# Optimization experiments

Measured on AMD Instinct MI355X. Metric: run time of the kernel, lower is better.

Reference implementation:

```python
"""Hybrid chunk-causal encoder trunk: DEPTH layers, each with parallel head groups (Hymba-style).

Each layer:
  h = RMSNorm(x)
  one combined input projection h @ w_in -> columns partitioned into
    group A (chunked gMLP spatial gating, 4 groups x 128 ch): u, v
    group B (differential attention, 4 heads): q (2 x 64 per head), k (2 x 64), v (128)
  A: u*(W_s RMSNorm(v) + b), W_s is 128x128 per group, block-lower-triangular at CHUNK granularity
  B: (softmax(q1 k1^T) - lambda softmax(q2 k2^T)) v, QK-norm, NoPE, chunk-causal mask, 128-query blocks
  per-group output RMSNorm, concat over groups, one output projection, residual add
  h = RMSNorm(x); gated MLP with causal depthwise conv (width 3) on the gate branch; residual add

Inputs: x (BATCH, SEQ, D_MODEL) float32 plus per-layer parameters stacked on a leading DEPTH axis.
Output: (BATCH, SEQ, D_MODEL).
"""
import math
import jax, jax.numpy as jnp
from jax import lax

D_MODEL = 1024
BATCH = 16
SEQ = 2048
DEPTH = 4

CHUNK = 64
MIX_WIDTH = D_MODEL
A_WIDTH = MIX_WIDTH // 2
B_WIDTH = MIX_WIDTH - A_WIDTH
A_HEADS = 4
A_HEAD_DIM = A_WIDTH // A_HEADS
SPATIAL_CHUNK = 128
DIFF_HEADS = 4
DIFF_HEAD_DIM = B_WIDTH // (2 * DIFF_HEADS)
Q_BLOCK = 128
D_FF = 2816
CONV_WIDTH = 3
EPS = 1e-6
IN_WIDTH = 2 * A_WIDTH + 3 * B_WIDTH


def rms_norm(x, w):
    xf = x.astype(jnp.float32)
    y = xf * lax.rsqrt(jnp.mean(xf * xf, axis=-1, keepdims=True) + EPS)
    return (y * w.astype(jnp.float32)).astype(x.dtype)


def chunk_causal_mask(q_pos, k_pos):
    return (k_pos[None, :] // CHUNK) <= (q_pos[:, None] // CHUNK)


def spatial_gating_unit(u, v, v_norm_w, w_s, b_s):
    bsz, seq, heads, dh = v.shape
    v = rms_norm(v, v_norm_w)
    n_chunks = seq // SPATIAL_CHUNK
    pos = jnp.arange(SPATIAL_CHUNK)
    mask = chunk_causal_mask(pos, pos)
    w = jnp.where(mask[None], w_s, jnp.zeros_like(w_s)).astype(v.dtype)
    vc = v.reshape(bsz, n_chunks, SPATIAL_CHUNK, heads, dh)
    mixed = jnp.einsum('hij,bnjhd->bnihd', w, vc) + b_s.T.astype(v.dtype)[None, None, :, :, None]
    return u * mixed.reshape(bsz, seq, heads, dh)


def diff_attention(q, k, v, lam):
    seq = q.shape[1]
    scale = DIFF_HEAD_DIM ** -0.5
    outs = []
    for qb in range(seq // Q_BLOCK):
        start, end = qb * Q_BLOCK, (qb + 1) * Q_BLOCK
        q_blk = q[:, start:end].astype(jnp.float32)
        k_blk = k[:, :end].astype(jnp.float32)
        s = jnp.einsum('bihcd,bjhcd->bhcij', q_blk, k_blk) * scale
        mask = chunk_causal_mask(jnp.arange(start, end), jnp.arange(end))
        s = jnp.where(mask, s, -jnp.inf)
        p = jax.nn.softmax(s, axis=-1)
        a = p[:, :, 0] - lam * p[:, :, 1]
        outs.append(jnp.einsum('bhij,bjhe->bihe', a, v[:, :end].astype(jnp.float32)))
    return jnp.concatenate(outs, axis=1).astype(v.dtype)


def causal_depthwise_conv(g, w, b):
    seq = g.shape[1]
    gp = jnp.pad(g, ((0, 0), (CONV_WIDTH - 1, 0), (0, 0)))
    out = b.astype(g.dtype)
    for tap in range(CONV_WIDTH):
        out = out + w[tap].astype(g.dtype) * gp[:, tap:tap + seq]
    return out


def hybrid_layer(x, layer_idx, norm_attn_w, w_in, gmlp_v_norm_w, spatial_w, spatial_b,
                 gmlp_out_norm_w, q_norm_w, k_norm_w, lambda_q1, lambda_k1, lambda_q2,
                 lambda_k2, diff_out_norm_w, w_out, norm_ffn_w, w_gate, w_up, conv_w,
                 conv_b, w_down):
    bsz, seq, _ = x.shape
    h = rms_norm(x, norm_attn_w)
    proj = h @ w_in
    splits = [A_WIDTH, 2 * A_WIDTH, 2 * A_WIDTH + B_WIDTH, 2 * A_WIDTH + 2 * B_WIDTH]
    a_u, a_v, b_q, b_k, b_v = jnp.split(proj, splits, axis=-1)

    a_u = jax.nn.gelu(a_u, approximate=False).reshape(bsz, seq, A_HEADS, A_HEAD_DIM)
    a_v = jax.nn.gelu(a_v, approximate=False).reshape(bsz, seq, A_HEADS, A_HEAD_DIM)
    a_out = spatial_gating_unit(a_u, a_v, gmlp_v_norm_w, spatial_w, spatial_b)
    a_out = rms_norm(a_out, gmlp_out_norm_w).reshape(bsz, seq, A_WIDTH)

    q = rms_norm(b_q.reshape(bsz, seq, DIFF_HEADS, 2, DIFF_HEAD_DIM), q_norm_w)
    k = rms_norm(b_k.reshape(bsz, seq, DIFF_HEADS, 2, DIFF_HEAD_DIM), k_norm_w)
    v = b_v.reshape(bsz, seq, DIFF_HEADS, 2 * DIFF_HEAD_DIM)
    lambda_init = 0.8 - 0.6 * math.exp(-0.3 * (layer_idx + 1))
    lam = (jnp.exp(jnp.sum(lambda_q1.astype(jnp.float32) * lambda_k1.astype(jnp.float32)))
           - jnp.exp(jnp.sum(lambda_q2.astype(jnp.float32) * lambda_k2.astype(jnp.float32)))
           + lambda_init)
    o = diff_attention(q, k, v, lam)
    b_out = (rms_norm(o, diff_out_norm_w) * (1.0 - lambda_init)).reshape(bsz, seq, B_WIDTH)

    x = x + jnp.concatenate([a_out, b_out], axis=-1) @ w_out

    h = rms_norm(x, norm_ffn_w)
    g = causal_depthwise_conv(h @ w_gate, conv_w, conv_b)
    f = jax.nn.silu(g) * (h @ w_up)
    return x + f @ w_down


def setup_inputs(seed: int = 0) -> dict:
    key = jax.random.key(seed)
    ks = jax.random.split(key, 20)
    f32 = jnp.float32
    L = DEPTH
    res_scale = (2 * DEPTH) ** -0.5

    def nrm(k, shape, scale):
        return jax.random.normal(k, shape, f32) * scale

    return {
        "x": nrm(ks[0], (BATCH, SEQ, D_MODEL), 1.0),
        "norm_attn_w": 1.0 + nrm(ks[1], (L, D_MODEL), 0.02),
        "w_in": nrm(ks[2], (L, D_MODEL, IN_WIDTH), D_MODEL ** -0.5),
        "gmlp_v_norm_w": 1.0 + nrm(ks[3], (L, A_HEADS, A_HEAD_DIM), 0.02),
        "spatial_w": nrm(ks[4], (L, A_HEADS, SPATIAL_CHUNK, SPATIAL_CHUNK), SPATIAL_CHUNK ** -0.5),
        "spatial_b": 1.0 + nrm(ks[5], (L, A_HEADS, SPATIAL_CHUNK), 0.02),
        "gmlp_out_norm_w": 1.0 + nrm(ks[6], (L, A_HEADS, A_HEAD_DIM), 0.02),
        "q_norm_w": 1.0 + nrm(ks[7], (L, DIFF_HEAD_DIM), 0.02),
        "k_norm_w": 1.0 + nrm(ks[8], (L, DIFF_HEAD_DIM), 0.02),
        "lambda_q1": nrm(ks[9], (L, DIFF_HEAD_DIM), 0.1),
        "lambda_k1": nrm(ks[10], (L, DIFF_HEAD_DIM), 0.1),
        "lambda_q2": nrm(ks[11], (L, DIFF_HEAD_DIM), 0.1),
        "lambda_k2": nrm(ks[12], (L, DIFF_HEAD_DIM), 0.1),
        "diff_out_norm_w": 1.0 + nrm(ks[13], (L, 2 * DIFF_HEAD_DIM), 0.02),
        "w_out": nrm(ks[14], (L, MIX_WIDTH, D_MODEL), MIX_WIDTH ** -0.5 * res_scale),
        "norm_ffn_w": 1.0 + nrm(ks[15], (L, D_MODEL), 0.02),
        "w_gate": nrm(ks[16], (L, D_MODEL, D_FF), D_MODEL ** -0.5),
        "w_up": nrm(ks[17], (L, D_MODEL, D_FF), D_MODEL ** -0.5),
        "conv_w": nrm(ks[18], (L, CONV_WIDTH, D_FF), CONV_WIDTH ** -0.5),
        "conv_b": nrm(jax.random.fold_in(ks[18], 1), (L, D_FF), 0.02),
        "w_down": nrm(ks[19], (L, D_FF, D_MODEL), D_FF ** -0.5 * res_scale),
    }


def reference(x, norm_attn_w, w_in, gmlp_v_norm_w, spatial_w, spatial_b, gmlp_out_norm_w,
              q_norm_w, k_norm_w, lambda_q1, lambda_k1, lambda_q2, lambda_k2,
              diff_out_norm_w, w_out, norm_ffn_w, w_gate, w_up, conv_w, conv_b, w_down):
    for layer in range(DEPTH):
        x = hybrid_layer(
            x, layer, norm_attn_w[layer], w_in[layer], gmlp_v_norm_w[layer], spatial_w[layer],
            spatial_b[layer], gmlp_out_norm_w[layer], q_norm_w[layer], k_norm_w[layer],
            lambda_q1[layer], lambda_k1[layer], lambda_q2[layer], lambda_k2[layer],
            diff_out_norm_w[layer], w_out[layer], norm_ffn_w[layer], w_gate[layer], w_up[layer],
            conv_w[layer], conv_b[layer], w_down[layer])
    return x
```

## Files before the change

### kernel.hip

```cpp
#include <hip/hip_runtime.h>
#include <hip/hip_cooperative_groups.h>
#include <cstdio>
#include <cmath>
#include <cstring>

typedef unsigned short bf16_t;
#define DI __device__ __forceinline__

constexpr int T_TOK = 32768, DM = 1024, SEQ = 2048, DFF = 2816, INW = 2560, NLAYER = 4;
constexpr float EPS = 1e-6f;
constexpr float QSCALE = 0.125f * 1.4426950408889634f;

constexpr size_t MiB = 1024ull * 1024ull;
constexpr size_t OFF_XB = 0;
constexpr size_t OFF_R = 64 * MiB;
constexpr size_t OFF_U = OFF_R, OFF_Q = OFF_R + 32 * MiB, OFF_KB = OFF_R + 64 * MiB, OFF_GVT = OFF_R + 96 * MiB, OFF_VT = OFF_R + 128 * MiB, OFF_MIX = OFF_R + 160 * MiB;
constexpr size_t OFF_F = OFF_R, OFF_GB = OFF_R + 176 * MiB, OFF_PB = OFF_R + 188 * MiB, OFF_UB = OFF_R + 200 * MiB;
constexpr size_t OFF_W = 288 * MiB, W_STRIDE = 24 * MiB;
constexpr size_t WO_IN = 0, WO_OUT = 5 * MiB, WO_GU = 7 * MiB, WO_DN = 18 * MiB, WO_SP = 23 * MiB + 512 * 1024;
constexpr size_t OFF_SS1 = 384 * MiB, OFF_SS2 = OFF_SS1 + 128 * 1024, OFF_SSV = OFF_SS2 + 128 * 1024;
constexpr size_t OFF_BAR = 385 * MiB;
constexpr size_t OFF_TMP1 = 386 * MiB, OFF_TMP2 = 418 * MiB;

DI int tid_opaque() { int t = threadIdx.x; asm volatile("" : "+v"(t)); return t; }
DI float bf2f(bf16_t b) { return __uint_as_float(((unsigned)b) << 16); }
DI bf16_t f2bf(float f) { unsigned u = __float_as_uint(f); u += 0x7FFFu + ((u >> 16) & 1u); return (bf16_t)(u >> 16); }
DI float gelu_exact(float x) { return 0.5f * x * (1.0f + erff(x * 0.70710678118654752f)); }
DI int permpos16(int k) { return (k & 3) + 4 * (k >> 3) + 8 * ((k >> 2) & 1); }
DI float wave_sum(float v) { for (int o = 32; o >= 1; o >>= 1) v += __shfl_xor(v, o); return v; }

struct LayerP {
  const float *norm_attn_w, *w_in, *v_norm_w, *sp_w, *sp_b, *out_norm_w, *q_norm_w, *k_norm_w, *lq1, *lk1, *lq2, *lk2, *diff_norm_w, *w_out, *norm_ffn_w, *w_gate, *w_up, *conv_w, *conv_b, *w_down;
  float lambda_init, pad0;
};
struct Params {
  const float* x; float* out; unsigned char* ws;
  LayerP L[NLAYER];
};

DI float compute_lam(const LayerP& lp) {
  const int lane = threadIdx.x & 63;
  float a = lp.lq1[lane] * lp.lk1[lane], b = lp.lq2[lane] * lp.lk2[lane];
  a = wave_sum(a); b = wave_sum(b);
  return expf(a) - expf(b) + lp.lambda_init;
}

__global__ __launch_bounds__(256) void n_prep_x(const float* x, bf16_t* XB, float* SS) {
  const int row = blockIdx.x * 4 + (threadIdx.x >> 6), lane = threadIdx.x & 63;
  const float* xp = x + (size_t)row * DM; float s = 0.f;
  for (int c = lane; c < DM; c += 64) { float v = xp[c]; s += v * v; XB[(size_t)row * DM + c] = f2bf(v); }
  s = wave_sum(s); if (lane == 0) SS[row] = s;
}
__global__ __launch_bounds__(256) void n_rowss(const float* x, float* SS) {
  const int row = blockIdx.x * 4 + (threadIdx.x >> 6), lane = threadIdx.x & 63;
  const float* xp = x + (size_t)row * DM; float s = 0.f;
  for (int c = lane; c < DM; c += 64) { float v = xp[c]; s += v * v; }
  s = wave_sum(s); if (lane == 0) SS[row] = s;
}
__global__ __launch_bounds__(256) void n_gemm(const bf16_t* A, int lda, const float* W, int ldw, int col0, int K, const float* kscale, const float* rowss, float* C, int ldc) {
  __shared__ float sA[16][65]; __shared__ float sB[16][64];
  const int tid = threadIdx.x, tx = tid & 15, ty = tid >> 4, m0 = blockIdx.y * 64, n0 = blockIdx.x * 64;
  float acc[4][4];
#pragma unroll
  for (int i = 0; i < 4; ++i)
#pragma unroll
    for (int j = 0; j < 4; ++j) acc[i][j] = 0.f;
  for (int k0 = 0; k0 < K; k0 += 16) {
    { const int r = tid >> 2, kk = (tid & 3) * 4; const bf16_t* ap = A + (size_t)(m0 + r) * lda + k0 + kk;
#pragma unroll
      for (int i = 0; i < 4; ++i) sA[kk + i][r] = bf2f(ap[i]) * (kscale ? kscale[k0 + kk + i] : 1.f); }
    { const int kk = tid >> 4, n = (tid & 15) * 4; const float* wp = W + (size_t)(k0 + kk) * ldw + col0 + n0 + n;
#pragma unroll
      for (int i = 0; i < 4; ++i) sB[kk][n + i] = wp[i]; }
    __syncthreads();
#pragma unroll
    for (int kk = 0; kk < 16; ++kk) {
      float a[4], b[4];
#pragma unroll
      for (int i = 0; i < 4; ++i) { a[i] = sA[kk][ty * 4 + i]; b[i] = sB[kk][tx * 4 + i]; }
#pragma unroll
      for (int i = 0; i < 4; ++i)
#pragma unroll
        for (int j = 0; j < 4; ++j) acc[i][j] += a[i] * b[j];
    }
    __syncthreads();
  }
#pragma unroll
  for (int i = 0; i < 4; ++i) { const int row = m0 + ty * 4 + i; const float rs = rowss ? rsqrtf(rowss[row] * (1.0f / DM) + EPS) : 1.f;
#pragma unroll
    for (int j = 0; j < 4; ++j) C[(size_t)row * ldc + n0 + tx * 4 + j] = acc[i][j] * rs; }
}
__global__ __launch_bounds__(256) void n_postA(const float* TMP, int slice, bf16_t* U, bf16_t* Q, bf16_t* KB, bf16_t* GVT, bf16_t* VT, const float* qw, const float* kw) {
  const int gid = blockIdx.x * 256 + threadIdx.x, t = gid >> 2, g = gid & 3;
  const float* tp = TMP + (size_t)t * 256 + g * 64; const int cb = slice * 256 + g * 64;
  if (cb < 512) { for (int d = 0; d < 64; ++d) U[(size_t)t * 512 + cb + d] = f2bf(gelu_exact(tp[d])); }
  else if (cb < 1024) { for (int d = 0; d < 64; ++d) GVT[(size_t)(cb - 512 + d) * T_TOK + t] = f2bf(gelu_exact(tp[d])); }
  else if (cb < 2048) { const bool isq = cb < 1536; float ss = 0.f; for (int d = 0; d < 64; ++d) ss += tp[d] * tp[d];
    const float rs = rsqrtf(ss * (1.0f / 64.0f) + EPS) * (isq ? QSCALE : 1.0f); const float* w = isq ? qw : kw; bf16_t* o = isq ? Q + (size_t)t * 512 + (cb - 1024) : KB + (size_t)t * 512 + (cb - 1536);
    for (int d = 0; d < 64; ++d) o[d] = f2bf(tp[d] * rs * w[d]); }
  else { const int tp16 = (t & ~15) + permpos16(t & 15); for (int d = 0; d < 64; ++d) VT[(size_t)(cb - 2048 + d) * T_TOK + tp16] = f2bf(tp[d]); }
}
__global__ __launch_bounds__(256) void n_ssv(const bf16_t* GVT, float* SSV) {
  const int gid = blockIdx.x * 256 + threadIdx.x, t = gid & (T_TOK - 1), h = gid >> 15; float s = 0.f;
  for (int d = 0; d < 128; ++d) { const float v = bf2f(GVT[(size_t)(h * 128 + d) * T_TOK + t]); s += v * v; }
  SSV[t * 4 + h] = s;
}
__global__ __launch_bounds__(128) void n_spatial(const bf16_t* U, const bf16_t* GVT, const float* SSV, const float* spw, const float* spb, const float* vnw, const float* onw, bf16_t* MIX) {
  const int t = blockIdx.x, h = blockIdx.y, d = threadIdx.x, t0 = t & ~127, i = t & 127, jmax = (i < 64) ? 64 : 128;
  __shared__ float red[2];
  float acc = 0.f; const float* wr = spw + ((size_t)h * 128 + i) * 128; const bf16_t* gp = GVT + (size_t)(h * 128 + d) * T_TOK + t0;
  for (int j = 0; j < jmax; ++j) acc += wr[j] * bf2f(gp[j]) * rsqrtf(SSV[(t0 + j) * 4 + h] * (1.0f / 128.0f) + EPS);
  const float mixed = acc * vnw[h * 128 + d] + spb[h * 128 + i];
  const float o = bf2f(U[(size_t)t * 512 + h * 128 + d]) * mixed;
  float ss = wave_sum(o * o); if ((d & 63) == 0) red[d >> 6] = ss; __syncthreads(); ss = red[0] + red[1];
  MIX[(size_t)t * 1024 + h * 128 + d] = f2bf(o * rsqrtf(ss * (1.0f / 128.0f) + EPS) * onw[h * 128 + d]);
}
__global__ __launch_bounds__(128) void n_attn(const bf16_t* Q, const bf16_t* KB, const bf16_t* VT, bf16_t* MIX, LayerP lp) {
  const int t = blockIdx.x, h = blockIdx.y, tid = threadIdx.x, b = t >> 11, s = t & 2047, nk = ((s >> 6) + 1) * 64;
  __shared__ float sq[128]; __shared__ float p1[2048]; __shared__ float p2[2048]; __shared__ float red[4];
  const float lam = compute_lam(lp);
  sq[tid] = bf2f(Q[(size_t)t * 512 + h * 128 + tid]); __syncthreads();
  float l1 = 0.f, l2 = 0.f;
  for (int key = tid; key < nk; key += 128) { const bf16_t* kp = KB + (size_t)(b * 2048 + key) * 512 + h * 128; float s1 = 0.f, s2 = 0.f;
    for (int d = 0; d < 64; ++d) { s1 += sq[d] * bf2f(kp[d]); s2 += sq[64 + d] * bf2f(kp[64 + d]); }
    const float e1 = exp2f(s1), e2 = exp2f(s2); p1[key] = e1; p2[key] = e2; l1 += e1; l2 += e2; }
  l1 = wave_sum(l1); l2 = wave_sum(l2); if ((tid & 63) == 0) { red[(tid >> 6) * 2] = l1; red[(tid >> 6) * 2 + 1] = l2; } __syncthreads();
  l1 = red[0] + red[2]; l2 = red[1] + red[3]; __syncthreads();
  const bf16_t* vp = VT + (size_t)(h * 128 + tid) * T_TOK + b * 2048; float o1 = 0.f, o2 = 0.f;
  for (int key = 0; key < nk; ++key) { const float v = bf2f(vp[(key & ~15) + permpos16(key & 15)]); o1 += p1[key] * v; o2 += p2[key] * v; }
  const float o = o1 / l1 - lam * o2 / l2;
  float ss = wave_sum(o * o); if ((tid & 63) == 0) red[tid >> 6] = ss; __syncthreads(); ss = red[0] + red[1];
  MIX[(size_t)t * 1024 + 512 + h * 128 + tid] = f2bf(o * rsqrtf(ss * (1.0f / 128.0f) + EPS) * lp.diff_norm_w[tid] * (1.0f - lp.lambda_init));
}
__global__ __launch_bounds__(256) void n_resid(const float* TMP, int col0, const float* base, float* X, bf16_t* XB) {
  const size_t gid = (size_t)blockIdx.x * 256 + threadIdx.x; const int t = (int)(gid >> 8), c = (int)(gid & 255);
  const size_t o = (size_t)t * DM + col0 + c; const float v = base[o] + TMP[gid]; X[o] = v; XB[o] = f2bf(v);
}
__global__ __launch_bounds__(256) void n_postD(const float* G, const float* Up, int col0, const float* cw, const float* cb, bf16_t* F) {
  const size_t gid = (size_t)blockIdx.x * 256 + threadIdx.x; const int t = (int)(gid >> 8), c = (int)(gid & 255), s = t & 2047, cc = col0 + c;
  float g = cw[2 * DFF + cc] * G[gid] + cb[cc];
  if (s >= 1) g += cw[DFF + cc] * G[gid - 256];
  if (s >= 2) g += cw[cc] * G[gid - 512];
  const float f = g / (1.0f + expf(-g)) * Up[gid];
  F[(size_t)t * DFF + cc] = f2bf(f);
}


namespace pg8 {
#define PG8_LAS __attribute__((address_space(3)))
typedef unsigned short bf16_t;
typedef short bf16x8 __attribute__((ext_vector_type(8)));
typedef float f32x4 __attribute__((ext_vector_type(4)));
typedef unsigned u32x4 __attribute__((ext_vector_type(4)));
constexpr int BM = 256, BK = 64, HALF = 128, HTB = HALF * BK * 2  , STAGE_BYTES = 8 * HTB, NXCD = 8, WGM = 8;

__host__ __device__ __forceinline__ int lds_byte(int r, int c) { const int st = (r >> 4) * 2 + (c >> 5), rr = r & 15, cc = c & 31, ob = rr * 64 + cc * 2; return st * 1024 + (ob ^ (((ob >> 9) & 1) << 5)); }
__host__ __device__ __forceinline__ void stage_rc(int b, int& R, int& C) { const int st = b / 1024, sb = b % 1024, swz = sb ^ (((sb >> 9) & 1) << 5); R = (st >> 1) * 16 + swz / 64; C = (st & 1) * 32 + (swz % 64) / 2; }
__host__ __device__ __forceinline__ int perm32(int rho) { const int n = rho >> 4, i = rho & 15; return 8 * (i >> 2) + 4 * n + (i & 3); }

struct Unit { int pm, pn; };
struct Gemm { const bf16_t* A; const bf16_t* Bt; int M, N, K; };

struct StaticOrder {
    int nM, nN, nwg, G, c;
    __host__ __device__ void init(int M, int N, int G_, int c_) { nM = M / BM; nN = N / BM; nwg = nM * nN; G = G_; c = c_; }
    __host__ __device__ bool next(int i, Unit& u) const {
        const long L = (long)i * G + c; if (L >= nwg) return false;
        int wgid = (int)L; { const int q = nwg / NXCD, r = nwg % NXCD, xcd = wgid % NXCD, off = wgid / NXCD; wgid = (xcd < r ? xcd * (q + 1) : r * (q + 1) + (xcd - r) * q) + off; }
        const int nig = WGM * nN, gid = wgid / nig, fm = gid * WGM, gsz = (nM - fm) < WGM ? (nM - fm) : WGM;
        u.pm = fm + ((wgid % nig) % gsz); u.pn = (wgid % nig) / gsz; return true;
    }
    __device__ __forceinline__ void a_ready(const Unit&) const {}
    __device__ __forceinline__ void done(const Unit&) const {}
};
template <class Epi, class Sched>
__device__ __forceinline__ void gemm_phase(PG8_LAS unsigned char* lds, const Gemm g, const Sched& S, const Epi& E) {
    const int tid = tid_opaque(), wid = __builtin_amdgcn_readfirstlane(tid >> 6), lane = tid & 63, wr = wid >> 2, wc = wid & 3, fr = lane & 15, fq = lane >> 4;
    const int K = g.K, nt = K / BK;
    unsigned voffA[2], voffB[2];
#pragma unroll
    for (int i = 0; i < 2; ++i) { int R, C; stage_rc(tid * 16 + i * 8192, R, C); const int Rb = Epi::PERM ? ((R & ~31) + perm32(R & 31)) : R;
        voffA[i] = (unsigned)(R * K + C) * 2u; voffB[i] = (unsigned)(Rb * K + C) * 2u; }
    const size_t kstep = (size_t)(BK * 2);
    const size_t hstep = (size_t)HALF * K * 2;
    const size_t tstep = 2 * hstep;
    const unsigned ldsw = (unsigned)wid * 1024u;
    const int aoff = lds_byte(wr * 64 + fr, fq * 8), boff = lds_byte(wc * 32 + fr, fq * 8);
#define PG8_SA(b, h) (((b) * 2 + (h)) * HTB)
#define PG8_SB(b, h) ((4 + (b) * 2 + (h)) * HTB)
#define PG8_STAGE(bufoff, gbase, voff) do { _Pragma("unroll") for (int _i = 0; _i < 2; ++_i) \
        __builtin_amdgcn_global_load_lds((const unsigned*)((const char*)(gbase) + (voff)[_i]), (PG8_LAS unsigned*)(lds + (bufoff) + ldsw + _i * 8192), 16, 0, 0); } while (0)
#define PG8_LDA(dst, b, h) do { _Pragma("unroll") for (int m = 0; m < 4; ++m) _Pragma("unroll") for (int k = 0; k < 2; ++k) dst[m][k] = *(const PG8_LAS bf16x8*)(lds + PG8_SA(b, h) + aoff + m * 2048 + k * 1024); } while (0)
#define PG8_LDB(dst, b, h) do { _Pragma("unroll") for (int n = 0; n < 2; ++n) _Pragma("unroll") for (int k = 0; k < 2; ++k) dst[n][k] = *(const PG8_LAS bf16x8*)(lds + PG8_SB(b, h) + boff + n * 2048 + k * 1024); } while (0)
#define PG8_MMA(ai, bj, At, Bt) do { __builtin_amdgcn_s_setprio(1); _Pragma("unroll") for (int m = 0; m < 4; ++m) _Pragma("unroll") for (int n = 0; n < 2; ++n) _Pragma("unroll") for (int k = 0; k < 2; ++k) \
        acc[ai][bj][m][n] = __builtin_amdgcn_mfma_f32_16x16x32_bf16(Bt[n][k], At[m][k], acc[ai][bj][m][n], 0, 0, 0); __builtin_amdgcn_s_setprio(0); } while (0)
#define PG8_WAIT_V(n) asm volatile("s_waitcnt vmcnt(" #n ")" ::: "memory")
#define PG8_WAIT_L(n) asm volatile("s_waitcnt lgkmcnt(" #n ")" ::: "memory")
#define PG8_BAR __builtin_amdgcn_s_barrier()
#define PG8_SCHED __builtin_amdgcn_sched_barrier(0)
    Unit cur, nxt; int ui = 0;
    if (!S.next(0, cur)) return;
    f32x4 acc[2][2][4][2];
#pragma unroll
    for (int a = 0; a < 2; ++a)
#pragma unroll
        for (int b = 0; b < 2; ++b)
#pragma unroll
            for (int m = 0; m < 4; ++m)
#pragma unroll
                for (int n = 0; n < 2; ++n) acc[a][b][m][n] = (f32x4){0.f, 0.f, 0.f, 0.f};
    bf16x8 At[4][2], B0[2][2], B1[2][2];
    const char* cA = (const char*)g.A + (size_t)cur.pm * tstep; const char* cB = (const char*)g.Bt + (size_t)cur.pn * tstep;
    S.a_ready(cur);
    PG8_STAGE(PG8_SB(0, 0), cB, voffB); PG8_STAGE(PG8_SA(0, 0), cA, voffA); PG8_STAGE(PG8_SB(0, 1), cB + hstep, voffB); PG8_STAGE(PG8_SA(0, 1), cA + hstep, voffA);
    if (wr == 1) PG8_BAR;
    PG8_WAIT_V(4); PG8_BAR;
    PG8_STAGE(PG8_SB(1, 0), cB + kstep, voffB); PG8_STAGE(PG8_SA(1, 0), cA + kstep, voffA); PG8_STAGE(PG8_SB(1, 1), cB + hstep + kstep, voffB);
    PG8_WAIT_V(6); PG8_BAR;
    for (;;) {
        const bool has_next = S.next(ui + 1, nxt);
        const char* nA = has_next ? (const char*)g.A + (size_t)nxt.pm * tstep : cA; const char* nB = has_next ? (const char*)g.Bt + (size_t)nxt.pn * tstep : cB;
        for (int t = 0; t < nt; t += 2) {
            const bool last = (t == nt - 2);
            const char* a1 = cA + (size_t)(t + 1) * kstep;
            const char* a2 = last ? nA : cA + (size_t)(t + 2) * kstep; const char* b2 = last ? nB : cB + (size_t)(t + 2) * kstep;
            const char* a3 = a2 + kstep; const char* b3 = b2 + kstep;
            if (last && has_next) S.a_ready(nxt);
            PG8_LDB(B0, 0, 0); PG8_SCHED; PG8_LDA(At, 0, 0); PG8_STAGE(PG8_SA(1, 1), a1 + hstep, voffA);
            PG8_WAIT_L(8); PG8_BAR; PG8_WAIT_L(0); PG8_MMA(0, 0, At, B0); PG8_BAR; PG8_SCHED;
            PG8_LDB(B1, 0, 1); PG8_STAGE(PG8_SB(0, 0), b2, voffB);
            PG8_BAR; PG8_WAIT_L(0); PG8_MMA(0, 1, At, B1); PG8_BAR;
            PG8_LDA(At, 0, 1); PG8_STAGE(PG8_SA(0, 0), a2, voffA);
            PG8_BAR; PG8_WAIT_L(0); PG8_MMA(1, 0, At, B0); PG8_BAR; PG8_SCHED;
            PG8_STAGE(PG8_SB(0, 1), b2 + hstep, voffB);
            PG8_WAIT_V(6); PG8_BAR; PG8_MMA(1, 1, At, B1); PG8_BAR;
            PG8_LDB(B0, 1, 0); PG8_SCHED; PG8_LDA(At, 1, 0); PG8_STAGE(PG8_SA(0, 1), a2 + hstep, voffA);
            PG8_WAIT_L(8); PG8_BAR; PG8_WAIT_L(0); PG8_MMA(0, 0, At, B0); PG8_BAR; PG8_SCHED;
            PG8_LDB(B1, 1, 1); PG8_STAGE(PG8_SB(1, 0), b3, voffB);
            PG8_BAR; PG8_WAIT_L(0); PG8_MMA(0, 1, At, B1); PG8_BAR;
            PG8_LDA(At, 1, 1); PG8_STAGE(PG8_SA(1, 0), a3, voffA);
            PG8_BAR; PG8_WAIT_L(0); PG8_MMA(1, 0, At, B0); PG8_BAR; PG8_SCHED;
            PG8_STAGE(PG8_SB(1, 1), b3 + hstep, voffB);
            PG8_WAIT_V(6); PG8_BAR; PG8_MMA(1, 1, At, B1); PG8_BAR;
        }
        if constexpr (!Epi::AFTER_DRAIN) { E(acc, cur, wr, wc, fr, fq); if constexpr (Epi::TWICE) { asm volatile("" ::: "memory"); E(acc, cur, wr, wc, fr, fq); } S.done(cur); }
        if (!has_next) break;
#pragma unroll
        for (int a = 0; a < 2; ++a)
#pragma unroll
            for (int b = 0; b < 2; ++b)
#pragma unroll
                for (int m = 0; m < 4; ++m)
#pragma unroll
                    for (int n = 0; n < 2; ++n) acc[a][b][m][n] = (f32x4){0.f, 0.f, 0.f, 0.f};
        cur = nxt; cA = nA; cB = nB; ++ui;
    }
    PG8_WAIT_V(0);
    if (wr == 0) PG8_BAR;
    PG8_BAR;
    if constexpr (Epi::AFTER_DRAIN) { E.fused(acc, cur, wr, wc, fr, fq, lds, wid, lane); S.done(cur); }
#undef PG8_SA
#undef PG8_SB
#undef PG8_STAGE
#undef PG8_LDA
#undef PG8_LDB
#undef PG8_MMA
#undef PG8_WAIT_V
#undef PG8_WAIT_L
#undef PG8_BAR
#undef PG8_SCHED
}
}

namespace cg = cooperative_groups;
using pg8::f32x4; using pg8::bf16x8; using pg8::Unit;
typedef unsigned u32x2_t __attribute__((ext_vector_type(2)));
typedef unsigned u32x4_t __attribute__((ext_vector_type(4)));
typedef float f32x16 __attribute__((ext_vector_type(16)));
typedef float f32x2_t __attribute__((ext_vector_type(2)));
#define LAS PG8_LAS
constexpr int LDS_BYTES = 131072 + 16;
#ifndef EN_MASK
#define EN_MASK 0x7f
#endif
#ifndef PROBE_EPI_D
#define PROBE_EPI_D 0
#endif
#ifndef PROBE_SYNC
#define PROBE_SYNC 0
#endif
#ifndef PROBE_MASK
#define PROBE_MASK 0x00
#endif

DI unsigned pk2(float lo, float hi) { unsigned r; asm volatile("v_cvt_pk_bf16_f32 %0, %1, %2" : "=v"(r) : "v"(lo), "v"(hi)); return r; }
DI float bflo(unsigned w) { return __uint_as_float(w << 16); }
DI float bfhi(unsigned w) { return __uint_as_float(w & 0xffff0000u); }
DI float gelu1(float v) {
  const float av = fabsf(v), t = __builtin_amdgcn_rcpf(av * 0.2316418882f + 1.0f);
  float q = t * 0.5307027145f + (-0.7265760135f); q = q * t + 0.7107068705f; q = q * t + (-0.142248368f); q = q * t + 0.127414796f; q = q * t;
  const float e = __builtin_amdgcn_exp2f((v * v) * (-0.72134752044f));
  const float m = v * (q * e);
  return v < 0.f ? m : v - m;
}
DI float rs1024(float ss) { return rsqrtf(ss * (1.0f / 1024.0f) + EPS); }

struct MParams { const float* in[21]; float* out; unsigned char* ws; int ph_lo, ph_hi; };
struct LP {
  const float *norm_attn_w, *w_in, *v_norm_w, *sp_w, *sp_b, *out_norm_w, *q_norm_w, *k_norm_w, *lq1, *lk1, *lq2, *lk2, *diff_norm_w, *w_out, *norm_ffn_w, *w_gate, *w_up, *conv_w, *conv_b, *w_down;
  float lambda_init;
  const bf16_t *WinT, *WoutT, *WguT, *WdT, *Wsp;
};
DI LP make_lp(const MParams& p, int l) {
  LP L;
  L.norm_attn_w = p.in[1] + (size_t)l * DM; L.w_in = p.in[2] + (size_t)l * DM * INW; L.v_norm_w = p.in[3] + (size_t)l * 512; L.sp_w = p.in[4] + (size_t)l * 65536; L.sp_b = p.in[5] + (size_t)l * 512;
  L.out_norm_w = p.in[6] + (size_t)l * 512; L.q_norm_w = p.in[7] + (size_t)l * 64; L.k_norm_w = p.in[8] + (size_t)l * 64; L.lq1 = p.in[9] + (size_t)l * 64; L.lk1 = p.in[10] + (size_t)l * 64;
  L.lq2 = p.in[11] + (size_t)l * 64; L.lk2 = p.in[12] + (size_t)l * 64; L.diff_norm_w = p.in[13] + (size_t)l * 128; L.w_out = p.in[14] + (size_t)l * DM * DM; L.norm_ffn_w = p.in[15] + (size_t)l * DM;
  L.w_gate = p.in[16] + (size_t)l * DM * DFF; L.w_up = p.in[17] + (size_t)l * DM * DFF; L.conv_w = p.in[18] + (size_t)l * 3 * DFF; L.conv_b = p.in[19] + (size_t)l * DFF; L.w_down = p.in[20] + (size_t)l * DFF * DM;
  L.lambda_init = 0.8f - 0.6f * expf(-0.3f * (float)(l + 1));
  const unsigned char* wb = p.ws + OFF_W + (size_t)l * W_STRIDE;
  L.WinT = (const bf16_t*)(wb + WO_IN); L.WoutT = (const bf16_t*)(wb + WO_OUT); L.WguT = (const bf16_t*)(wb + WO_GU); L.WdT = (const bf16_t*)(wb + WO_DN); L.Wsp = (const bf16_t*)(wb + WO_SP);
  return L;
}
DI float lam_of(const LP& lp) {
  const int lane = threadIdx.x & 63;
  float a = lp.lq1[lane] * lp.lk1[lane], b = lp.lq2[lane] * lp.lk2[lane];
  a = wave_sum(a); b = wave_sum(b);
  return expf(a) - expf(b) + lp.lambda_init;
}

DI void conv_item(bf16_t* dst, int K, int row, int kg, const float* src, int ld, int col, const float* ks) {
  float v[32];
#pragma unroll
  for (int i = 0; i < 32; ++i) v[i] = src[(size_t)(kg * 32 + i) * ld + col];
  if (ks) {
#pragma unroll
    for (int i = 0; i < 32; i += 4) { const f32x4 s = *(const f32x4*)(ks + kg * 32 + i); v[i] *= s[0]; v[i + 1] *= s[1]; v[i + 2] *= s[2]; v[i + 3] *= s[3]; }
  }
  u32x4_t* d = (u32x4_t*)(dst + (size_t)row * K + kg * 32);
#pragma unroll
  for (int i = 0; i < 4; ++i) { u32x4_t w; w.x = pk2(v[8 * i], v[8 * i + 1]); w.y = pk2(v[8 * i + 2], v[8 * i + 3]); w.z = pk2(v[8 * i + 4], v[8 * i + 5]); w.w = pk2(v[8 * i + 6], v[8 * i + 7]); d[i] = w; }
}
DI int perm_logical(int p) {
  const int bj = p >> 7, wc = (p >> 5) & 3, n = (p >> 4) & 1, fq = (p >> 2) & 3, e = p & 3;
  return 64 * wc + 32 * bj + 8 * fq + 4 * n + e;
}
DI void prologue(const MParams& p) {
  const int tidp = tid_opaque(); const int gtid = blockIdx.x * 512 + tidp, gsz = gridDim.x * 512;
  unsigned char* ws = p.ws;
  { const int gw = gtid >> 6, nw = gsz >> 6, lane = threadIdx.x & 63; bf16_t* XB = (bf16_t*)(ws + OFF_XB); float* SS1 = (float*)(ws + OFF_SS1);
    for (int row = gw; row < T_TOK; row += nw) { const float* xp = p.in[0] + (size_t)row * DM; float s = 0.f;
#pragma unroll
      for (int i = 0; i < 4; ++i) { const f32x4 v = *(const f32x4*)(xp + i * 256 + lane * 4); s += v[0] * v[0] + v[1] * v[1] + v[2] * v[2] + v[3] * v[3];
        u32x2_t w; w.x = pk2(v[0], v[1]); w.y = pk2(v[2], v[3]); *(u32x2_t*)(XB + (size_t)row * DM + i * 256 + lane * 4) = w; }
      s = wave_sum(s); if (lane == 0) SS1[row] = s; } }
  { float* SSV = (float*)(ws + OFF_SSV); for (int i = gtid; i < T_TOK * 4; i += gsz) SSV[i] = 0.f; }
  { unsigned* bw = (unsigned*)(ws + OFF_BAR); for (int i = gtid; i < 3456; i += gsz) bw[i] = 0u; }
  for (int l = 0; l < NLAYER; ++l) {
    const LP lp = make_lp(p, l);
    for (int w = gtid; w < 2560 * 32; w += gsz) { const int row = w % 2560, kg = w / 2560; int col;
      if (row < 1536) { const int L = (row & ~255) + perm_logical(row & 255); col = L < 512 ? L : L + 512; }
      else { const int r = row - 1536; col = r < 512 ? 512 + r : 1536 + r; }
      conv_item((bf16_t*)lp.WinT, 1024, row, kg, lp.w_in, INW, col, lp.norm_attn_w); }
    for (int w = gtid; w < 1024 * 32; w += gsz) { const int row = w % 1024, kg = w / 1024; conv_item((bf16_t*)lp.WoutT, 1024, row, kg, lp.w_out, DM, row, nullptr); }
    for (int w = gtid; w < 5632 * 32; w += gsz) { const int row = w % 5632, kg = w / 5632; const int pn = row >> 8, pp = row & 255, bj = pp >> 7;
      const int q = pp & 127, wc = (q >> 5) & 3, n = (q >> 4) & 1, fq = (q >> 2) & 3, e = q & 3; const int cc = 128 * pn + 32 * wc + 8 * fq + 4 * n + e;
      conv_item((bf16_t*)lp.WguT, 1024, row, kg, bj ? lp.w_up : lp.w_gate, DFF, cc, lp.norm_ffn_w); }
    for (int w = gtid; w < 1024 * 88; w += gsz) { const int row = w % 1024, kg = w / 1024; conv_item((bf16_t*)lp.WdT, DFF, row, kg, lp.w_down, DM, row, nullptr); }
    for (int i = gtid; i < 65536; i += gsz) { const int jj = i & 127, ii = (i >> 7) & 127; ((bf16_t*)lp.Wsp)[i] = ((jj >> 6) <= (ii >> 6)) ? f2bf(lp.sp_w[i]) : (bf16_t)0; }
  }
}

struct EpiResid {
  static constexpr bool PERM = false, AFTER_DRAIN = false, TWICE = false;
  const float* base; float* X; bf16_t* XB; float* SS;
  DI void operator()(const f32x4 (&acc)[2][2][4][2], const Unit& u, int wr, int wc, int fr, int fq) const {
    const int row0 = u.pm * 256 + wr * 64 + fr, col0 = u.pn * 256 + wc * 32 + 4 * fq;
    f32x4 nb[2][2];
#pragma unroll
    for (int bj = 0; bj < 2; ++bj)
#pragma unroll
      for (int n = 0; n < 2; ++n) nb[bj][n] = *(const f32x4*)(base + (size_t)row0 * DM + col0 + bj * 128 + n * 16);
#pragma unroll
    for (int g = 0; g < 8; ++g) { const int ai = g >> 2, m = g & 3; const int row = row0 + ai * 128 + m * 16; const size_t ro = (size_t)row * DM + col0; float ss = 0.f;
      f32x4 cbv[2][2];
#pragma unroll
      for (int bj = 0; bj < 2; ++bj)
#pragma unroll
        for (int n = 0; n < 2; ++n) cbv[bj][n] = nb[bj][n];
      if (g < 7) { const int r2 = row0 + ((g + 1) >> 2) * 128 + ((g + 1) & 3) * 16;
#pragma unroll
        for (int bj = 0; bj < 2; ++bj)
#pragma unroll
          for (int n = 0; n < 2; ++n) nb[bj][n] = *(const f32x4*)(base + (size_t)r2 * DM + col0 + bj * 128 + n * 16); }
#pragma unroll
      for (int bj = 0; bj < 2; ++bj)
#pragma unroll
        for (int n = 0; n < 2; ++n) { const size_t o = ro + bj * 128 + n * 16; const f32x4 v = acc[ai][bj][m][n] + cbv[bj][n]; *(f32x4*)(X + o) = v;
          u32x2_t w; w.x = pk2(v[0], v[1]); w.y = pk2(v[2], v[3]); *(u32x2_t*)(XB + o) = w; ss += (v[0] * v[0] + v[1] * v[1]) + (v[2] * v[2] + v[3] * v[3]); }
      ss += __shfl_xor(ss, 16); ss += __shfl_xor(ss, 32); if (fq == 0) unsafeAtomicAdd(SS + row, ss);
      asm volatile("" ::: "memory"); }
  }
};
struct EpiA1 {
  static constexpr bool PERM = false, AFTER_DRAIN = false, TWICE = false;
  const float* SS1; bf16_t *U, *Q, *KB; const float *qw, *kw;
  DI void operator()(const f32x4 (&acc)[2][2][4][2], const Unit& u, int wr, int wc, int fr, int fq) const {
    const int row0 = u.pm * 256 + wr * 64 + fr, lc0 = wc * 64 + 8 * fq, region = u.pn >> 1;
    float rsv[8];
#pragma unroll
    for (int g = 0; g < 8; ++g) rsv[g] = SS1[row0 + (g >> 2) * 128 + (g & 3) * 16];
    if (region == 0) {
#pragma unroll
      for (int g = 0; g < 8; ++g) { const int ai = g >> 2, m = g & 3; const int row = row0 + ai * 128 + m * 16; const float rs = rs1024(rsv[g]);
#pragma unroll
        for (int bj = 0; bj < 2; ++bj) { const f32x4 a = acc[ai][bj][m][0] * rs, b = acc[ai][bj][m][1] * rs; u32x4_t w;
          w.x = pk2(gelu1(a[0]), gelu1(a[1])); w.y = pk2(gelu1(a[2]), gelu1(a[3])); w.z = pk2(gelu1(b[0]), gelu1(b[1])); w.w = pk2(gelu1(b[2]), gelu1(b[3]));
          *(u32x4_t*)(U + (size_t)row * 512 + u.pn * 256 + lc0 + 32 * bj) = w; } }
    } else {
      const bool isq = region == 1; const float* wp = (isq ? qw : kw) + 8 * fq; bf16_t* dst = (isq ? Q : KB) + (u.pn & 1) * 256 + lc0; const float sc = isq ? QSCALE : 1.0f;
      f32x4 wv[2][2];
#pragma unroll
      for (int bj = 0; bj < 2; ++bj)
#pragma unroll
        for (int n = 0; n < 2; ++n) wv[bj][n] = *(const f32x4*)(wp + 32 * bj + 4 * n);
#pragma unroll
      for (int g = 0; g < 8; ++g) { const int ai = g >> 2, m = g & 3; const int row = row0 + ai * 128 + m * 16; const float rs = rs1024(rsv[g]); float ss = 0.f; f32x4 v[2][2];
#pragma unroll
        for (int bj = 0; bj < 2; ++bj)
#pragma unroll
          for (int n = 0; n < 2; ++n) { v[bj][n] = acc[ai][bj][m][n] * rs; const f32x4 t = v[bj][n]; ss += (t[0] * t[0] + t[1] * t[1]) + (t[2] * t[2] + t[3] * t[3]); }
        ss += __shfl_xor(ss, 16); ss += __shfl_xor(ss, 32);
        const float r2 = rsqrtf(ss * (1.0f / 64.0f) + EPS) * sc;
#pragma unroll
        for (int bj = 0; bj < 2; ++bj) { const f32x4 a = v[bj][0] * r2 * wv[bj][0], b = v[bj][1] * r2 * wv[bj][1]; u32x4_t w;
          w.x = pk2(a[0], a[1]); w.y = pk2(a[2], a[3]); w.z = pk2(b[0], b[1]); w.w = pk2(b[2], b[3]);
          *(u32x4_t*)(dst + (size_t)row * 512 + 32 * bj) = w; } }
    }
  }
};
struct EpiA2 {
  static constexpr bool PERM = false, AFTER_DRAIN = false, TWICE = false;
  const float* SS1; bf16_t *GVT, *VT; float* SSV;
  DI void operator()(const f32x4 (&acc)[2][2][4][2], const Unit& u, int wr, int wc, int fr, int fq) const {
    const int colbase = u.pn * 256 + wc * 32;
    f32x4 rs[2][2];
#pragma unroll
    for (int bj = 0; bj < 2; ++bj)
#pragma unroll
      for (int n = 0; n < 2; ++n) { const f32x4 s = *(const f32x4*)(SS1 + colbase + bj * 128 + n * 16 + 4 * fq); rs[bj][n] = (f32x4){rs1024(s[0]), rs1024(s[1]), rs1024(s[2]), rs1024(s[3])}; }
    if (u.pm < 2) {
#pragma unroll
      for (int ai = 0; ai < 2; ++ai) { const int head = 2 * u.pm + ai;
#pragma unroll
        for (int bj = 0; bj < 2; ++bj)
#pragma unroll
          for (int n = 0; n < 2; ++n) { f32x4 sq = (f32x4){0.f, 0.f, 0.f, 0.f}; const int tok = colbase + bj * 128 + n * 16 + 4 * fq;
#pragma unroll
            for (int m = 0; m < 4; ++m) { const int row = u.pm * 256 + ai * 128 + wr * 64 + m * 16 + fr;
              const f32x4 a = acc[ai][bj][m][n] * rs[bj][n]; f32x4 g; g[0] = gelu1(a[0]); g[1] = gelu1(a[1]); g[2] = gelu1(a[2]); g[3] = gelu1(a[3]);
              u32x2_t w; w.x = pk2(g[0], g[1]); w.y = pk2(g[2], g[3]); *(u32x2_t*)(GVT + (size_t)row * T_TOK + tok) = w; sq += g * g; }
#pragma unroll
            for (int e = 0; e < 4; ++e) { float s = sq[e]; s += __shfl_xor(s, 1); s += __shfl_xor(s, 2); s += __shfl_xor(s, 4); s += __shfl_xor(s, 8); sq[e] = s; }
            if (fr == 0) {
#pragma unroll
              for (int e = 0; e < 4; ++e) unsafeAtomicAdd(SSV + (size_t)(tok + e) * 4 + head, sq[e]); }
            asm volatile("" ::: "memory"); } }
    } else {
#pragma unroll
      for (int ai = 0; ai < 2; ++ai)
#pragma unroll
        for (int m = 0; m < 4; ++m) { const int row = (u.pm - 2) * 256 + ai * 128 + wr * 64 + m * 16 + fr;
#pragma unroll
          for (int bj = 0; bj < 2; ++bj)
#pragma unroll
            for (int n = 0; n < 2; ++n) { const f32x4 a = acc[ai][bj][m][n] * rs[bj][n]; u32x2_t w; w.x = pk2(a[0], a[1]); w.y = pk2(a[2], a[3]);
              *(u32x2_t*)(VT + (size_t)row * T_TOK + colbase + bj * 128 + n * 16 + 8 * (fq & 1) + 4 * (fq >> 1)) = w; } }
    }
  }
};
struct EpiD {
  static constexpr bool PERM = false, AFTER_DRAIN = false, TWICE = (PROBE_EPI_D != 0);
  const float* SS2; const float *cw, *cb; bf16_t* F; float *GB, *PB, *UB;
  DI void operator()(const f32x4 (&acc)[2][2][4][2], const Unit& u, int wr, int wc, int fr, int fq) const {
    const int cbase = u.pn * 128 + wc * 32 + 8 * fq;
    const int src1 = fq * 16 + ((fr + 15) & 15), src2 = fq * 16 + ((fr + 14) & 15);
    const int rb0 = u.pm * 256 + wr * 64;
    float rsv[8]; f32x4 w0[2], w1[2], w2[2], bb[2];
#pragma unroll
    for (int g = 0; g < 8; ++g) rsv[g] = SS2[rb0 + (g >> 2) * 128 + (g & 3) * 16 + fr];
#pragma unroll
    for (int n = 0; n < 2; ++n) { w0[n] = *(const f32x4*)(cw + cbase + 4 * n); w1[n] = *(const f32x4*)(cw + DFF + cbase + 4 * n); w2[n] = *(const f32x4*)(cw + 2 * DFF + cbase + 4 * n); bb[n] = *(const f32x4*)(cb + cbase + 4 * n); }
#pragma unroll
    for (int ai = 0; ai < 2; ++ai) {
      const int rb = rb0 + ai * 128, bd = rb >> 6;
      float rs[4];
#pragma unroll
      for (int m = 0; m < 4; ++m) rs[m] = rs1024(rsv[ai * 4 + m]);
      unsigned fo[4][4];
#pragma unroll
      for (int n = 0; n < 2; ++n) {
        const int cn = cbase + 4 * n;
        f32x4 pg, ug, gg; float fv[4][4];
#pragma unroll
        for (int e = 0; e < 4; ++e) {
          float G[4], r1[4], r2[4];
#pragma unroll
          for (int m = 0; m < 4; ++m) { G[m] = acc[ai][0][m][n][e] * rs[m]; r1[m] = __shfl(G[m], src1); r2[m] = __shfl(G[m], src2); }
#pragma unroll
          for (int m = 0; m < 4; ++m) {
            const float p1 = (fr >= 1) ? r1[m] : (m > 0 ? r1[m > 0 ? m - 1 : 0] : 0.f);
            const float p2 = (fr >= 2) ? r2[m] : (m > 0 ? r2[m > 0 ? m - 1 : 0] : 0.f);
            const float g = w2[n][e] * G[m] + w1[n][e] * p1 + w0[n][e] * p2 + bb[n][e];
            const float uv = acc[ai][1][m][n][e] * rs[m];
            if (m == 0) { pg[e] = g; ug[e] = uv; }
            if (m == 3) gg[e] = G[3];
            fv[m][e] = g * __builtin_amdgcn_rcpf(1.0f + __expf(-g)) * uv;
          }
        }
#pragma unroll
        for (int m = 0; m < 4; ++m) { fo[m][2 * n] = pk2(fv[m][0], fv[m][1]); fo[m][2 * n + 1] = pk2(fv[m][2], fv[m][3]); }
        if (fr < 2) { *(f32x4*)(PB + (size_t)(bd * 2 + fr) * DFF + cn) = pg; *(f32x4*)(UB + (size_t)(bd * 2 + fr) * DFF + cn) = ug; }
        if (fr >= 14) { *(f32x4*)(GB + (size_t)(bd * 2 + fr - 14) * DFF + cn) = gg; }
      }
#pragma unroll
      for (int m = 0; m < 4; ++m) {
        if (!(m == 0 && fr < 2)) { u32x4_t w; w.x = fo[m][0]; w.y = fo[m][1]; w.z = fo[m][2]; w.w = fo[m][3]; *(u32x4_t*)(F + (size_t)(rb + 16 * m + fr) * DFF + cbase) = w; }
      }
    }
  }
};
DI void fixup_phase(const LP& lp, unsigned char* ws) {
  const float *GB = (const float*)(ws + OFF_GB), *PB = (const float*)(ws + OFF_PB), *UB = (const float*)(ws + OFF_UB); bf16_t* F = (bf16_t*)(ws + OFF_F);
  const int gtid = blockIdx.x * 512 + tid_opaque(), gsz = gridDim.x * 512;
  for (int w = gtid; w < 512 * 2 * 704; w += gsz) {
    const int c = (w % 704) * 4, j = (w / 704) & 1, bd = w / 1408;
    f32x4 g = *(const f32x4*)(PB + (size_t)(bd * 2 + j) * DFF + c);
    if (bd & 31) { const f32x4 gm1 = *(const f32x4*)(GB + (size_t)((bd - 1) * 2 + 1) * DFF + c); const f32x4 w0 = *(const f32x4*)(lp.conv_w + c);
      if (j == 0) { const f32x4 gm2 = *(const f32x4*)(GB + (size_t)((bd - 1) * 2) * DFF + c); const f32x4 w1 = *(const f32x4*)(lp.conv_w + DFF + c); g += w1 * gm1 + w0 * gm2; }
      else g += w0 * gm1; }
    const f32x4 uv = *(const f32x4*)(UB + (size_t)(bd * 2 + j) * DFF + c); float f[4];
#pragma unroll
    for (int e = 0; e < 4; ++e) f[e] = g[e] * __builtin_amdgcn_rcpf(1.0f + __expf(-g[e])) * uv[e];
    u32x2_t o; o.x = pk2(f[0], f[1]); o.y = pk2(f[2], f[3]);
    *(u32x2_t*)(F + (size_t)(bd * 64 + j) * DFF + c) = o;
  }
}

DI void spatial_phase(const LP& lp, unsigned char* ws, LAS unsigned char* lds) {
  const bf16_t *U = (const bf16_t*)(ws + OFF_U), *GVT = (const bf16_t*)(ws + OFF_GVT); const float* SSV = (const float*)(ws + OFF_SSV); bf16_t* MIX = (bf16_t*)(ws + OFF_MIX);
  LAS float* sr = (LAS float*)lds;
  const int tid = tid_opaque(), lane = tid & 63, w = __builtin_amdgcn_readfirstlane(tid >> 6), l15 = lane & 15, kq = lane >> 4;
  for (int it = blockIdx.x; it < 1024; it += gridDim.x) {
    const int h = it & 3, tok0 = (it >> 2) * 128;
    if (tid < 128) sr[tid] = rsqrtf(SSV[(size_t)(tok0 + tid) * 4 + h] * (1.0f / 128.0f) + EPS);
    __syncthreads();
    const int i0 = 16 * w, nks = (w < 4) ? 2 : 4, irow = tok0 + i0 + l15;
    bf16x8 yf[4];
#pragma unroll
    for (int ks = 0; ks < 4; ++ks) {
      u32x4_t o = (u32x4_t){0u, 0u, 0u, 0u};
      if (ks < nks) { const u32x4_t raw = *(const u32x4_t*)(lp.Wsp + (size_t)(h * 128 + i0 + l15) * 128 + ks * 32 + kq * 8);
        const LAS float* s = sr + ks * 32 + kq * 8;
        o.x = pk2(bflo(raw.x) * s[0], bfhi(raw.x) * s[1]); o.y = pk2(bflo(raw.y) * s[2], bfhi(raw.y) * s[3]); o.z = pk2(bflo(raw.z) * s[4], bfhi(raw.z) * s[5]); o.w = pk2(bflo(raw.w) * s[6], bfhi(raw.w) * s[7]); }
      yf[ks] = __builtin_bit_cast(bf16x8, o);
    }
    const float bias = lp.sp_b[h * 128 + i0 + l15];
    float o[8][4]; float ss = 0.f;
#pragma unroll
    for (int dt = 0; dt < 8; ++dt) {
      f32x4 acc = (f32x4){0.f, 0.f, 0.f, 0.f};
#pragma unroll
      for (int ks = 0; ks < 4; ++ks) if (ks < nks) {
        const bf16x8 xf = *(const bf16x8*)(GVT + (size_t)(h * 128 + 16 * dt + l15) * T_TOK + tok0 + ks * 32 + kq * 8);
        acc = __builtin_amdgcn_mfma_f32_16x16x32_bf16(xf, yf[ks], acc, 0, 0, 0); }
      const int d0 = 16 * dt + 4 * kq; const f32x4 wv = *(const f32x4*)(lp.v_norm_w + h * 128 + d0);
      const u32x2_t ur = *(const u32x2_t*)(U + (size_t)irow * 512 + h * 128 + d0);
      o[dt][0] = bflo(ur.x) * (acc[0] * wv[0] + bias); o[dt][1] = bfhi(ur.x) * (acc[1] * wv[1] + bias); o[dt][2] = bflo(ur.y) * (acc[2] * wv[2] + bias); o[dt][3] = bfhi(ur.y) * (acc[3] * wv[3] + bias);
      ss += (o[dt][0] * o[dt][0] + o[dt][1] * o[dt][1]) + (o[dt][2] * o[dt][2] + o[dt][3] * o[dt][3]);
    }
    ss += __shfl_xor(ss, 16); ss += __shfl_xor(ss, 32);
    const float rs = rsqrtf(ss * (1.0f / 128.0f) + EPS);
#pragma unroll
    for (int dt = 0; dt < 8; ++dt) { const int d0 = 16 * dt + 4 * kq; const f32x4 wo = *(const f32x4*)(lp.out_norm_w + h * 128 + d0);
      u32x2_t q; q.x = pk2(o[dt][0] * rs * wo[0], o[dt][1] * rs * wo[1]); q.y = pk2(o[dt][2] * rs * wo[2], o[dt][3] * rs * wo[3]);
      *(u32x2_t*)(MIX + (size_t)irow * 1024 + h * 128 + d0) = q; }
    __syncthreads();
  }
}

DI void attn_phase(const MParams& p, int l, LAS unsigned char* lds) {
  unsigned char* ws = p.ws;
  const bf16_t *Q = (const bf16_t*)(ws + OFF_Q), *KB = (const bf16_t*)(ws + OFF_KB), *VT = (const bf16_t*)(ws + OFF_VT); bf16_t* MIX = (bf16_t*)(ws + OFF_MIX);
  constexpr int KBUF = 16384, VBUF = 16384, STG = KBUF + VBUF, QOFF = 2 * STG;
  static_assert(QOFF + 65536 <= LDS_BYTES, "attention LDS");
  const float lambda_init = 0.8f - 0.6f * expf(-0.3f * (float)(l + 1));
  const float* dnw = p.in[13] + l * 128;
#pragma unroll 1
  for (int pi = blockIdx.x; pi < 256; pi += gridDim.x) {
    const int b = pi >> 4, h = (pi >> 2) & 3, j = pi & 3;
#pragma unroll 1
    for (int it = 0; it < 2; ++it) {
      const int tid = tid_opaque(), lane = tid & 63, w = __builtin_amdgcn_readfirstlane(tid >> 6), l31 = lane & 31, hh = lane >> 5;
      const int qb = it ? j : 7 - j, t0 = b * 2048 + 256 * qb, ntl = 4 * qb + 4, ntw = 4 * qb + (w >> 1) + 1;
#pragma unroll
      for (int i = 0; i < 8; ++i) { const int P = (w * 8 + i) * 64 + lane, row = P >> 4, pos = P & 15, pc = pos ^ (row & 15);
        __builtin_amdgcn_global_load_lds((const unsigned*)(Q + (size_t)(t0 + row) * 512 + h * 128 + pc * 8), (LAS unsigned*)(lds + QOFF + (w * 8 + i) * 1024), 16, 0, 0); }
      const bf16_t* kbase = KB + (size_t)(b * 2048) * 512 + h * 128; const bf16_t* vbase = VT + (size_t)(h * 128) * T_TOK + b * 2048;
      int koff[2], voff[2];
#pragma unroll
      for (int i = 0; i < 2; ++i) { const int P = (w * 2 + i) * 64 + lane; { const int row = P >> 4, pos = P & 15, pc = pos ^ (row & 15); koff[i] = row * 512 + pc * 8; }
        { const int row = P >> 3, pos = P & 7, pc = pos ^ ((row >> 1) & 7); voff[i] = row * T_TOK + pc * 8; } }
#define ATT_STAGE(kt, buf) do { _Pragma("unroll") for (int i = 0; i < 2; ++i) { \
        __builtin_amdgcn_global_load_lds((const unsigned*)(kbase + (size_t)(kt) * (64 * 512) + koff[i]), (LAS unsigned*)(lds + (buf) * STG + (w * 2 + i) * 1024), 16, 0, 0); \
        __builtin_amdgcn_global_load_lds((const unsigned*)(vbase + (kt) * 64 + voff[i]), (LAS unsigned*)(lds + (buf) * STG + KBUF + (w * 2 + i) * 1024), 16, 0, 0); } } while (0)
      ATT_STAGE(0, 0);
      asm volatile("s_waitcnt vmcnt(0)" ::: "memory");
      __syncthreads();
      f32x16 O[2][4];
#pragma unroll
      for (int c = 0; c < 2; ++c)
#pragma unroll
        for (int bk = 0; bk < 4; ++bk)
#pragma unroll
          for (int i = 0; i < 16; ++i) O[c][bk][i] = 0.f;
      float lsum[2] = {0.f, 0.f};
      const int qr = 32 * w + l31;
      int k_lane = l31 * 256 + ((hh ^ (l31 & 15)) << 4), q_lane = QOFF + qr * 256 + ((hh ^ (qr & 15)) << 4), v_lane = KBUF + l31 * 128 + ((hh ^ ((l31 >> 1) & 7)) << 4);
#pragma unroll 1
      for (int kt = 0; kt < ntl; ++kt) {
        if (kt + 1 < ntl) ATT_STAGE(kt + 1, (kt + 1) & 1);
        if (kt < ntw) {
          asm volatile("" : "+v"(k_lane), "+v"(q_lane), "+v"(v_lane));
          const LAS unsigned char* tb = lds + (kt & 1) * STG;
#pragma unroll
          for (int kb = 0; kb < 2; ++kb) {
            bf16x8 pf[2][2];
#pragma unroll
            for (int c = 0; c < 2; ++c) {
              f32x16 S;
#pragma unroll
              for (int i = 0; i < 16; ++i) S[i] = 0.f;
#pragma unroll
              for (int ks = 0; ks < 4; ++ks) {
                const int xo = (c * 8 + ks * 2) << 4;
                const bf16x8 qf = *(const LAS bf16x8*)(lds + (q_lane ^ xo));
                const bf16x8 kf = *(const LAS bf16x8*)(tb + (k_lane ^ xo) + kb * 8192);
                S = __builtin_amdgcn_mfma_f32_32x32x16_bf16(kf, qf, S, 0, 0, 0);
              }
              float ls = 0.f;
#pragma unroll
              for (int hs = 0; hs < 2; ++hs) { u32x4_t pw;
#pragma unroll
                for (int t = 0; t < 4; ++t) { const float a = __builtin_amdgcn_exp2f(S[8 * hs + 2 * t]), bq = __builtin_amdgcn_exp2f(S[8 * hs + 2 * t + 1]); ls += a + bq; pw[t] = pk2(a, bq); }
                pf[c][hs] = __builtin_bit_cast(bf16x8, pw); }
              lsum[c] += ls;
              __builtin_amdgcn_sched_barrier(0);
            }
#pragma unroll
            for (int bk = 0; bk < 4; ++bk) {
              const bf16x8 v0 = *(const LAS bf16x8*)(tb + (v_lane ^ ((2 * kb) << 5)) + bk * 4096);
              const bf16x8 v1 = *(const LAS bf16x8*)(tb + (v_lane ^ ((2 * kb + 1) << 5)) + bk * 4096);
              O[0][bk] = __builtin_amdgcn_mfma_f32_32x32x16_bf16(v0, pf[0][0], O[0][bk], 0, 0, 0);
              O[1][bk] = __builtin_amdgcn_mfma_f32_32x32x16_bf16(v0, pf[1][0], O[1][bk], 0, 0, 0);
              O[0][bk] = __builtin_amdgcn_mfma_f32_32x32x16_bf16(v1, pf[0][1], O[0][bk], 0, 0, 0);
              O[1][bk] = __builtin_amdgcn_mfma_f32_32x32x16_bf16(v1, pf[1][1], O[1][bk], 0, 0, 0);
              __builtin_amdgcn_sched_barrier(0);
            }
          }
        }
        asm volatile("s_waitcnt vmcnt(0)" ::: "memory");
        __syncthreads();
      }
#undef ATT_STAGE
      const int tid2 = tid_opaque(), lane2 = tid2 & 63, w2 = __builtin_amdgcn_readfirstlane(tid2 >> 6), hh2 = lane2 >> 5, qr2 = 32 * w2 + (lane2 & 31);
      float lam;
      { const float* q1 = p.in[9] + l * 64; const float* k1 = p.in[10] + l * 64; const float* q2 = p.in[11] + l * 64; const float* k2 = p.in[12] + l * 64;
        float a = q1[lane2] * k1[lane2], bq = q2[lane2] * k2[lane2]; a = wave_sum(a); bq = wave_sum(bq); lam = expf(a) - expf(bq) + lambda_init; }
      float l1 = lsum[0], l2 = lsum[1]; l1 += __shfl_xor(l1, 32); l2 += __shfl_xor(l2, 32);
      const float inv1 = 1.0f / l1, inv2 = lam / l2; float ss = 0.f;
#pragma unroll
      for (int bk = 0; bk < 4; ++bk)
#pragma unroll
        for (int i = 0; i < 16; ++i) { const float o = O[0][bk][i] * inv1 - O[1][bk][i] * inv2; O[0][bk][i] = o; ss += o * o; }
      ss += __shfl_xor(ss, 32);
      const float rs = rsqrtf(ss * (1.0f / 128.0f) + EPS) * (1.0f - lambda_init);
      bf16_t* orow = MIX + (size_t)(t0 + qr2) * 1024 + 512 + h * 128;
#pragma unroll
      for (int bk = 0; bk < 4; ++bk)
#pragma unroll
        for (int g = 0; g < 4; ++g) { const int dv0 = 32 * bk + 8 * g + 4 * hh2; const f32x4 wv = *(const f32x4*)(dnw + dv0);
          u32x2_t q; q.x = pk2(O[0][bk][4 * g] * rs * wv[0], O[0][bk][4 * g + 1] * rs * wv[1]); q.y = pk2(O[0][bk][4 * g + 2] * rs * wv[2], O[0][bk][4 * g + 3] * rs * wv[3]);
          *(u32x2_t*)(orow + dv0) = q; }
    }
  }
}


#define XB_TMO      128
#define XB_XCNT(j)  (256  + 64 * (j))
#define XB_XSUB(j)  (1280 + 64 * (j))
#define XB_XGEN(j)  (2304 + 64 * (j))
#define XB_TOP      3328
#define XB_TOPGEN   3392
#define XCD_BAR_WORDS 3456
#define XB_SPIN_CAP (1u << 18)

__device__ __forceinline__ unsigned xb_ld(unsigned* p)              { return __hip_atomic_load(p, __ATOMIC_RELAXED, __HIP_MEMORY_SCOPE_AGENT); }
__device__ __forceinline__ unsigned xb_add(unsigned* p, unsigned v) { return __hip_atomic_fetch_add(p, v, __ATOMIC_RELAXED, __HIP_MEMORY_SCOPE_AGENT); }
__device__ __forceinline__ unsigned xb_xcc_id() { return (unsigned)__builtin_amdgcn_s_getreg((3 << 11) | 20) & 0xFu; }
#define XB_SPIN(cond, bar) do { unsigned _sp = 0; while (cond) { __builtin_amdgcn_s_sleep(1); \
    if ((++_sp & 255u) == 0u) { if (xb_ld(&(bar)[XB_TMO])) break; if (_sp > XB_SPIN_CAP) { atomicAdd(&(bar)[XB_TMO], 1u); break; } } } } while (0)

struct XcdBarrier {
    unsigned* bar; unsigned x;
    volatile LAS unsigned* st;
};

__device__ __forceinline__ XcdBarrier xcd_barrier_post(unsigned* bar, volatile LAS unsigned* st) {
    XcdBarrier b; b.bar = bar; b.x = xb_xcc_id(); b.st = st;
    if (threadIdx.x == 0) (void)xb_add(&bar[XB_XCNT(b.x)], 1u);
    return b;
}
__device__ __forceinline__ void xcd_barrier_complete(unsigned* bar, unsigned x, unsigned& nloc, unsigned& nx) {
    const unsigned G = gridDim.x * gridDim.y * gridDim.z;
    unsigned sum, cnt, mine, sp = 0u;
    for (;;) {
        sum = 0u; cnt = 0u; mine = 0u;
#pragma unroll
        for (unsigned j = 0; j < 16; ++j) { const unsigned c = xb_ld(&bar[XB_XCNT(j)]); sum += c; cnt += (c > 0u) ? 1u : 0u; mine = (j == x) ? c : mine; }
        if (sum == G) break;
        __builtin_amdgcn_s_sleep(1);
        if ((++sp & 255u) == 0u) { if (xb_ld(&bar[XB_TMO])) break; if (sp > XB_SPIN_CAP) { atomicAdd(&bar[XB_TMO], 1u); break; } }
    }
    nloc = mine > 0u ? mine : 1u; nx = cnt > 0u ? cnt : 1u;
}

__device__ __forceinline__ void xcd_barrier(const XcdBarrier& b) {
    asm volatile("s_waitcnt vmcnt(0)" ::: "memory");
    __syncthreads();
    if (threadIdx.x == 0) {
        unsigned* bar = b.bar;
        __builtin_amdgcn_s_waitcnt(0);
        unsigned nloc = b.st[0], nx = b.st[1];
        if (nloc == 0u) { xcd_barrier_complete(bar, b.x, nloc, nx); b.st[0] = nloc; b.st[1] = nx; }
        const unsigned old = xb_add(&bar[XB_XSUB(b.x)], 1u);
        const unsigned gen = old / nloc;
        if (old + 1u == (gen + 1u) * nloc) {
            __builtin_amdgcn_fence(__ATOMIC_RELEASE, "agent");
            asm volatile("s_waitcnt vmcnt(0)" ::: "memory");
            const unsigned og = xb_add(&bar[XB_TOP], 1u);
            const unsigned tg = og / nx;
            if (og + 1u == (tg + 1u) * nx) xb_add(&bar[XB_TOPGEN], 1u);
            else XB_SPIN(xb_ld(&bar[XB_TOPGEN]) == tg, bar);
            __builtin_amdgcn_fence(__ATOMIC_ACQUIRE, "agent");
            xb_add(&bar[XB_XGEN(b.x)], 1u);
            asm volatile("s_waitcnt vmcnt(0)" ::: "memory");
        } else {
            XB_SPIN(xb_ld(&bar[XB_XGEN(b.x)]) == gen, bar);
            __builtin_amdgcn_fence(__ATOMIC_ACQUIRE, "agent");
            asm volatile("s_waitcnt vmcnt(0)" ::: "memory");
        }
    }
    __syncthreads();
}

DI void zero_f32(float* p, int n) { for (int i = blockIdx.x * 512 + tid_opaque(); i < n; i += gridDim.x * 512) p[i] = 0.f; }

DI void phaseA(const MParams& p, int l, LAS unsigned char* lds) {
  unsigned char* ws = p.ws; const bf16_t* XB = (const bf16_t*)(ws + OFF_XB); const bf16_t* WinT = (const bf16_t*)(ws + OFF_W + (size_t)l * W_STRIDE + WO_IN); const float* SS1 = (const float*)(ws + OFF_SS1);
  zero_f32((float*)(ws + OFF_SS2), T_TOK);
  { pg8::Gemm g{XB, WinT, T_TOK, 1536, DM}; pg8::StaticOrder S; S.init(T_TOK, 1536, gridDim.x, blockIdx.x);
    EpiA1 E{SS1, (bf16_t*)(ws + OFF_U), (bf16_t*)(ws + OFF_Q), (bf16_t*)(ws + OFF_KB), p.in[7] + l * 64, p.in[8] + l * 64}; pg8::gemm_phase<EpiA1, pg8::StaticOrder>(lds, g, S, E); }
  { pg8::Gemm g{WinT + (size_t)1536 * DM, XB, 1024, T_TOK, DM}; pg8::StaticOrder S; S.init(1024, T_TOK, gridDim.x, blockIdx.x);
    EpiA2 E{SS1, (bf16_t*)(ws + OFF_GVT), (bf16_t*)(ws + OFF_VT), (float*)(ws + OFF_SSV)}; pg8::gemm_phase<EpiA2, pg8::StaticOrder>(lds, g, S, E); }
}
DI void phaseCE(const MParams& p, int l, bool isC, LAS unsigned char* lds) {
  unsigned char* ws = p.ws; const unsigned char* wb = ws + OFF_W + (size_t)l * W_STRIDE;
  if (isC) zero_f32((float*)(ws + OFF_SS1), T_TOK);
  pg8::Gemm g{(const bf16_t*)(ws + (isC ? OFF_MIX : OFF_F)), (const bf16_t*)(wb + (isC ? WO_OUT : WO_DN)), T_TOK, DM, isC ? DM : DFF}; pg8::StaticOrder S; S.init(T_TOK, DM, gridDim.x, blockIdx.x);
  EpiResid E{(isC && l == 0) ? p.in[0] : p.out, p.out, (bf16_t*)(ws + OFF_XB), (float*)(ws + (isC ? OFF_SS2 : OFF_SS1))}; pg8::gemm_phase<EpiResid, pg8::StaticOrder>(lds, g, S, E);
}
DI void phaseD(const MParams& p, int l, LAS unsigned char* lds) {
  unsigned char* ws = p.ws;
  zero_f32((float*)(ws + OFF_SSV), T_TOK * 4);
  pg8::Gemm g{(const bf16_t*)(ws + OFF_XB), (const bf16_t*)(ws + OFF_W + (size_t)l * W_STRIDE + WO_GU), T_TOK, 2 * DFF, DM}; pg8::StaticOrder S; S.init(T_TOK, 2 * DFF, gridDim.x, blockIdx.x);
  EpiD E{(const float*)(ws + OFF_SS2), p.in[18] + (size_t)l * 3 * DFF, p.in[19] + (size_t)l * DFF, (bf16_t*)(ws + OFF_F), (float*)(ws + OFF_GB), (float*)(ws + OFF_PB), (float*)(ws + OFF_UB)};
  pg8::gemm_phase<EpiD, pg8::StaticOrder>(lds, g, S, E);
}

__global__ void __launch_bounds__(512) k_run(MParams p) {
  extern __shared__ __attribute__((aligned(16))) unsigned char lds_raw[];
  LAS unsigned char* lds = (LAS unsigned char*)lds_raw;
  cg::grid_group grid = cg::this_grid();
  if (threadIdx.x < 4) ((LAS unsigned*)(lds + 131072))[threadIdx.x] = 0u;
  __syncthreads();
  XcdBarrier xbar; xbar.bar = (unsigned*)(p.ws + OFF_BAR); xbar.x = 0; xbar.st = (volatile LAS unsigned*)(lds + 131072);
  for (int ph = p.ph_lo; ph < p.ph_hi; ++ph) {
    for (int rep = 0; rep < 1 + ((PROBE_MASK >> (ph == 0 ? 6 : (ph - 1) % 6)) & 1); ++rep) {
    if (ph == 0) { if (EN_MASK & 1) prologue(p); }
    else {
      const int l = (ph - 1) / 6, s = (ph - 1) % 6;
      if (s == 0) { if (EN_MASK & 2) phaseA(p, l, lds); }
      else if (s == 1) { if (EN_MASK & 4) attn_phase(p, l, lds); if (EN_MASK & 8) { const LP lp = make_lp(p, l); spatial_phase(lp, p.ws, lds); } }
      else if (s == 2 || s == 5) { if (EN_MASK & 16) phaseCE(p, l, s == 2, lds); }
      else if (s == 3) { if (EN_MASK & 32) phaseD(p, l, lds); }
      else { if (EN_MASK & 64) { const LP lp = make_lp(p, l); fixup_phase(lp, p.ws); } }
    }
    }
    if (ph + 1 < p.ph_hi) {
      if (ph == 0 || p.ph_lo != 0) {
        grid.sync();
        if (p.ph_lo == 0) xbar = xcd_barrier_post((unsigned*)(p.ws + OFF_BAR), (volatile LAS unsigned*)(lds + 131072));
      } else xcd_barrier(xbar);
    }
  }
}

#ifndef OPT_MASK
#define OPT_MASK 0x7f
#endif
static void launch_opt(const MParams& base, int ph_lo, int ph_hi, hipStream_t st) {
  MParams a = base; a.ph_lo = ph_lo; a.ph_hi = ph_hi;
  hipLaunchKernelGGL(k_run, dim3(256), dim3(512), LDS_BYTES, st, a);
}
static void run_layer(const Params& p, const MParams& mp, int l, hipStream_t st) {
  const LayerP& lp = p.L[l]; unsigned char* ws = p.ws;
  bf16_t *XB = (bf16_t*)(ws + OFF_XB), *U = (bf16_t*)(ws + OFF_U), *Q = (bf16_t*)(ws + OFF_Q), *KB = (bf16_t*)(ws + OFF_KB), *GVT = (bf16_t*)(ws + OFF_GVT), *VT = (bf16_t*)(ws + OFF_VT), *MIX = (bf16_t*)(ws + OFF_MIX), *F = (bf16_t*)(ws + OFF_F);
  float *SS1 = (float*)(ws + OFF_SS1), *SS2 = (float*)(ws + OFF_SS2), *SSV = (float*)(ws + OFF_SSV), *TMP1 = (float*)(ws + OFF_TMP1), *TMP2 = (float*)(ws + OFF_TMP2);
  const float* base = (l == 0) ? p.x : p.out; const int ph0 = 1 + 6 * l;
  if (OPT_MASK & 1) { hipMemsetAsync(SSV, 0, T_TOK * 16, st); launch_opt(mp, ph0, ph0 + 1, st); }
  else {
    for (int s = 0; s < 10; ++s) {
      n_gemm<<<dim3(4, T_TOK / 64), 256, 0, st>>>(XB, DM, lp.w_in, INW, s * 256, DM, lp.norm_attn_w, SS1, TMP1, 256);
      n_postA<<<T_TOK * 4 / 256, 256, 0, st>>>(TMP1, s, U, Q, KB, GVT, VT, lp.q_norm_w, lp.k_norm_w);
    }
    n_ssv<<<T_TOK * 4 / 256, 256, 0, st>>>(GVT, SSV);
  }
  if (OPT_MASK & 2) launch_opt(mp, ph0 + 1, ph0 + 2, st);
  else {
    n_spatial<<<dim3(T_TOK, 4), 128, 0, st>>>(U, GVT, SSV, lp.sp_w, lp.sp_b, lp.v_norm_w, lp.out_norm_w, MIX);
    n_attn<<<dim3(T_TOK, 4), 128, 0, st>>>(Q, KB, VT, MIX, lp);
  }
  if (OPT_MASK & 4) { hipMemsetAsync(SS2, 0, T_TOK * 4, st); launch_opt(mp, ph0 + 2, ph0 + 3, st); }
  else {
    for (int s = 0; s < 4; ++s) {
      n_gemm<<<dim3(4, T_TOK / 64), 256, 0, st>>>(MIX, DM, lp.w_out, DM, s * 256, DM, nullptr, nullptr, TMP1, 256);
      n_resid<<<T_TOK, 256, 0, st>>>(TMP1, s * 256, base, p.out, XB);
    }
    n_rowss<<<T_TOK / 4, 256, 0, st>>>(p.out, SS2);
  }
  if (OPT_MASK & 8) { launch_opt(mp, ph0 + 3, ph0 + 4, st); launch_opt(mp, ph0 + 4, ph0 + 5, st); }
  else {
    for (int s = 0; s < 11; ++s) {
      n_gemm<<<dim3(4, T_TOK / 64), 256, 0, st>>>(XB, DM, lp.w_gate, DFF, s * 256, DM, lp.norm_ffn_w, SS2, TMP1, 256);
      n_gemm<<<dim3(4, T_TOK / 64), 256, 0, st>>>(XB, DM, lp.w_up, DFF, s * 256, DM, lp.norm_ffn_w, SS2, TMP2, 256);
      n_postD<<<T_TOK, 256, 0, st>>>(TMP1, TMP2, s * 256, lp.conv_w, lp.conv_b, F);
    }
  }
  if (OPT_MASK & 32) { hipMemsetAsync(SS1, 0, T_TOK * 4, st); launch_opt(mp, ph0 + 5, ph0 + 6, st); }
  else {
    for (int s = 0; s < 4; ++s) {
      n_gemm<<<dim3(4, T_TOK / 64), 256, 0, st>>>(F, DFF, lp.w_down, DM, s * 256, DFF, nullptr, nullptr, TMP1, 256);
      n_resid<<<T_TOK, 256, 0, st>>>(TMP1, s * 256, p.out, p.out, XB);
    }
    n_rowss<<<T_TOK / 4, 256, 0, st>>>(p.out, SS1);
  }
}

extern "C" void kernel_launch(void* const* d_in, const int* in_sizes, int n_in, void* d_out, int out_size, void* d_ws, size_t ws_size, hipStream_t stream) {
  static int inited = 0;
  if (!inited) { hipFuncSetAttribute((const void*)k_run, hipFuncAttributeMaxDynamicSharedMemorySize, LDS_BYTES); inited = 1; }
  MParams mp; memset(&mp, 0, sizeof(mp));
  for (int i = 0; i < 21; ++i) mp.in[i] = (const float*)d_in[i];
  mp.out = (float*)d_out; mp.ws = (unsigned char*)d_ws;
  if (OPT_MASK == 0x7f) {
    static int grid_blocks = 0;
    if (!grid_blocks) { int dev = 0, cus = 0, per_cu = 0; hipGetDevice(&dev); hipDeviceGetAttribute(&cus, hipDeviceAttributeMultiprocessorCount, dev);
      hipOccupancyMaxActiveBlocksPerMultiprocessor(&per_cu, (const void*)k_run, 512, LDS_BYTES); if (per_cu < 1) per_cu = 1; grid_blocks = cus * per_cu; if (grid_blocks > 256) grid_blocks = 256; }
    mp.ph_lo = 0; mp.ph_hi = 1 + 6 * NLAYER;
    void* args[] = {&mp};
    hipError_t e = hipLaunchCooperativeKernel((const void*)k_run, dim3(grid_blocks), dim3(512), args, LDS_BYTES, stream);
    if (e != hipSuccess) fprintf(stderr, "cooperative launch failed: %s (grid %d)\n", hipGetErrorString(e), grid_blocks);
    return;
  }
  Params p; memset(&p, 0, sizeof(p));
  p.x = (const float*)d_in[0]; p.out = (float*)d_out; p.ws = (unsigned char*)d_ws;
  for (int l = 0; l < NLAYER; ++l) {
    LayerP& L = p.L[l];
    L.norm_attn_w = (const float*)d_in[1] + (size_t)l * DM; L.w_in = (const float*)d_in[2] + (size_t)l * DM * INW; L.v_norm_w = (const float*)d_in[3] + (size_t)l * 512;
    L.sp_w = (const float*)d_in[4] + (size_t)l * 4 * 128 * 128; L.sp_b = (const float*)d_in[5] + (size_t)l * 512; L.out_norm_w = (const float*)d_in[6] + (size_t)l * 512;
    L.q_norm_w = (const float*)d_in[7] + (size_t)l * 64; L.k_norm_w = (const float*)d_in[8] + (size_t)l * 64;
    L.lq1 = (const float*)d_in[9] + (size_t)l * 64; L.lk1 = (const float*)d_in[10] + (size_t)l * 64; L.lq2 = (const float*)d_in[11] + (size_t)l * 64; L.lk2 = (const float*)d_in[12] + (size_t)l * 64;
    L.diff_norm_w = (const float*)d_in[13] + (size_t)l * 128; L.w_out = (const float*)d_in[14] + (size_t)l * DM * DM; L.norm_ffn_w = (const float*)d_in[15] + (size_t)l * DM;
    L.w_gate = (const float*)d_in[16] + (size_t)l * DM * DFF; L.w_up = (const float*)d_in[17] + (size_t)l * DM * DFF; L.conv_w = (const float*)d_in[18] + (size_t)l * 3 * DFF;
    L.conv_b = (const float*)d_in[19] + (size_t)l * DFF; L.w_down = (const float*)d_in[20] + (size_t)l * DFF * DM;
    L.lambda_init = (float)(0.8 - 0.6 * exp(-0.3 * (double)(l + 1)));
  }
  launch_opt(mp, 0, 1, stream);
  for (int l = 0; l < NLAYER; ++l) run_layer(p, mp, l, stream);
}
```

Baseline: 4.864 ms.

## Drop fp32 residual stream, use bf16 residual with fixed-point sum-of-squares atomics

The residual epilogue no longer writes or reads an fp32 copy of the hidden state between layers. It reads the bf16 XB buffer as the residual base and writes fp32 output only in the final layer's down-projection. Row sum-of-squares accumulators become 64-bit fixed-point atomic adds, which makes the reductions deterministic. The unused non-cooperative fallback kernels are also removed, and probe macros for duplicated epilogues are added. This cuts fp32 traffic on the residual path, but keeping the residual in bf16 across layers loses precision, and fixed-point sums can overflow or lose resolution.

```diff
diff --git a/kernel.hip b/kernel.hip
--- a/kernel.hip
+++ b/kernel.hip
@@ -18,8 +18,8 @@
 constexpr size_t OFF_F = OFF_R, OFF_GB = OFF_R + 176 * MiB, OFF_PB = OFF_R + 188 * MiB, OFF_UB = OFF_R + 200 * MiB;
 constexpr size_t OFF_W = 288 * MiB, W_STRIDE = 24 * MiB;
 constexpr size_t WO_IN = 0, WO_OUT = 5 * MiB, WO_GU = 7 * MiB, WO_DN = 18 * MiB, WO_SP = 23 * MiB + 512 * 1024;
-constexpr size_t OFF_SS1 = 384 * MiB, OFF_SS2 = OFF_SS1 + 128 * 1024, OFF_SSV = OFF_SS2 + 128 * 1024;
-constexpr size_t OFF_BAR = 385 * MiB;
+constexpr size_t OFF_SS1 = 384 * MiB, OFF_SS2 = OFF_SS1 + 256 * 1024, OFF_SSV = OFF_SS2 + 256 * 1024;
+constexpr size_t OFF_BAR = 385 * MiB + 512 * 1024;
 constexpr size_t OFF_TMP1 = 386 * MiB, OFF_TMP2 = 418 * MiB;
 
 DI int tid_opaque() { int t = threadIdx.x; asm volatile("" : "+v"(t)); return t; }
@@ -28,123 +28,6 @@
 DI float gelu_exact(float x) { return 0.5f * x * (1.0f + erff(x * 0.70710678118654752f)); }
 DI int permpos16(int k) { return (k & 3) + 4 * (k >> 3) + 8 * ((k >> 2) & 1); }
 DI float wave_sum(float v) { for (int o = 32; o >= 1; o >>= 1) v += __shfl_xor(v, o); return v; }
-
-struct LayerP {
-  const float *norm_attn_w, *w_in, *v_norm_w, *sp_w, *sp_b, *out_norm_w, *q_norm_w, *k_norm_w, *lq1, *lk1, *lq2, *lk2, *diff_norm_w, *w_out, *norm_ffn_w, *w_gate, *w_up, *conv_w, *conv_b, *w_down;
-  float lambda_init, pad0;
-};
-struct Params {
-  const float* x; float* out; unsigned char* ws;
-  LayerP L[NLAYER];
-};
-
-DI float compute_lam(const LayerP& lp) {
-  const int lane = threadIdx.x & 63;
-  float a = lp.lq1[lane] * lp.lk1[lane], b = lp.lq2[lane] * lp.lk2[lane];
-  a = wave_sum(a); b = wave_sum(b);
-  return expf(a) - expf(b) + lp.lambda_init;
-}
-
-__global__ __launch_bounds__(256) void n_prep_x(const float* x, bf16_t* XB, float* SS) {
-  const int row = blockIdx.x * 4 + (threadIdx.x >> 6), lane = threadIdx.x & 63;
-  const float* xp = x + (size_t)row * DM; float s = 0.f;
-  for (int c = lane; c < DM; c += 64) { float v = xp[c]; s += v * v; XB[(size_t)row * DM + c] = f2bf(v); }
-  s = wave_sum(s); if (lane == 0) SS[row] = s;
-}
-__global__ __launch_bounds__(256) void n_rowss(const float* x, float* SS) {
-  const int row = blockIdx.x * 4 + (threadIdx.x >> 6), lane = threadIdx.x & 63;
-  const float* xp = x + (size_t)row * DM; float s = 0.f;
-  for (int c = lane; c < DM; c += 64) { float v = xp[c]; s += v * v; }
-  s = wave_sum(s); if (lane == 0) SS[row] = s;
-}
-__global__ __launch_bounds__(256) void n_gemm(const bf16_t* A, int lda, const float* W, int ldw, int col0, int K, const float* kscale, const float* rowss, float* C, int ldc) {
-  __shared__ float sA[16][65]; __shared__ float sB[16][64];
-  const int tid = threadIdx.x, tx = tid & 15, ty = tid >> 4, m0 = blockIdx.y * 64, n0 = blockIdx.x * 64;
-  float acc[4][4];
-#pragma unroll
-  for (int i = 0; i < 4; ++i)
-#pragma unroll
-    for (int j = 0; j < 4; ++j) acc[i][j] = 0.f;
-  for (int k0 = 0; k0 < K; k0 += 16) {
-    { const int r = tid >> 2, kk = (tid & 3) * 4; const bf16_t* ap = A + (size_t)(m0 + r) * lda + k0 + kk;
-#pragma unroll
-      for (int i = 0; i < 4; ++i) sA[kk + i][r] = bf2f(ap[i]) * (kscale ? kscale[k0 + kk + i] : 1.f); }
-    { const int kk = tid >> 4, n = (tid & 15) * 4; const float* wp = W + (size_t)(k0 + kk) * ldw + col0 + n0 + n;
-#pragma unroll
-      for (int i = 0; i < 4; ++i) sB[kk][n + i] = wp[i]; }
-    __syncthreads();
-#pragma unroll
-    for (int kk = 0; kk < 16; ++kk) {
-      float a[4], b[4];
-#pragma unroll
-      for (int i = 0; i < 4; ++i) { a[i] = sA[kk][ty * 4 + i]; b[i] = sB[kk][tx * 4 + i]; }
-#pragma unroll
-      for (int i = 0; i < 4; ++i)
-#pragma unroll
-        for (int j = 0; j < 4; ++j) acc[i][j] += a[i] * b[j];
-    }
-    __syncthreads();
-  }
-#pragma unroll
-  for (int i = 0; i < 4; ++i) { const int row = m0 + ty * 4 + i; const float rs = rowss ? rsqrtf(rowss[row] * (1.0f / DM) + EPS) : 1.f;
-#pragma unroll
-    for (int j = 0; j < 4; ++j) C[(size_t)row * ldc + n0 + tx * 4 + j] = acc[i][j] * rs; }
-}
-__global__ __launch_bounds__(256) void n_postA(const float* TMP, int slice, bf16_t* U, bf16_t* Q, bf16_t* KB, bf16_t* GVT, bf16_t* VT, const float* qw, const float* kw) {
-  const int gid = blockIdx.x * 256 + threadIdx.x, t = gid >> 2, g = gid & 3;
-  const float* tp = TMP + (size_t)t * 256 + g * 64; const int cb = slice * 256 + g * 64;
-  if (cb < 512) { for (int d = 0; d < 64; ++d) U[(size_t)t * 512 + cb + d] = f2bf(gelu_exact(tp[d])); }
-  else if (cb < 1024) { for (int d = 0; d < 64; ++d) GVT[(size_t)(cb - 512 + d) * T_TOK + t] = f2bf(gelu_exact(tp[d])); }
-  else if (cb < 2048) { const bool isq = cb < 1536; float ss = 0.f; for (int d = 0; d < 64; ++d) ss += tp[d] * tp[d];
-    const float rs = rsqrtf(ss * (1.0f / 64.0f) + EPS) * (isq ? QSCALE : 1.0f); const float* w = isq ? qw : kw; bf16_t* o = isq ? Q + (size_t)t * 512 + (cb - 1024) : KB + (size_t)t * 512 + (cb - 1536);
-    for (int d = 0; d < 64; ++d) o[d] = f2bf(tp[d] * rs * w[d]); }
-  else { const int tp16 = (t & ~15) + permpos16(t & 15); for (int d = 0; d < 64; ++d) VT[(size_t)(cb - 2048 + d) * T_TOK + tp16] = f2bf(tp[d]); }
-}
-__global__ __launch_bounds__(256) void n_ssv(const bf16_t* GVT, float* SSV) {
-  const int gid = blockIdx.x * 256 + threadIdx.x, t = gid & (T_TOK - 1), h = gid >> 15; float s = 0.f;
-  for (int d = 0; d < 128; ++d) { const float v = bf2f(GVT[(size_t)(h * 128 + d) * T_TOK + t]); s += v * v; }
-  SSV[t * 4 + h] = s;
-}
-__global__ __launch_bounds__(128) void n_spatial(const bf16_t* U, const bf16_t* GVT, const float* SSV, const float* spw, const float* spb, const float* vnw, const float* onw, bf16_t* MIX) {
-  const int t = blockIdx.x, h = blockIdx.y, d = threadIdx.x, t0 = t & ~127, i = t & 127, jmax = (i < 64) ? 64 : 128;
-  __shared__ float red[2];
-  float acc = 0.f; const float* wr = spw + ((size_t)h * 128 + i) * 128; const bf16_t* gp = GVT + (size_t)(h * 128 + d) * T_TOK + t0;
-  for (int j = 0; j < jmax; ++j) acc += wr[j] * bf2f(gp[j]) * rsqrtf(SSV[(t0 + j) * 4 + h] * (1.0f / 128.0f) + EPS);
-  const float mixed = acc * vnw[h * 128 + d] + spb[h * 128 + i];
-  const float o = bf2f(U[(size_t)t * 512 + h * 128 + d]) * mixed;
-  float ss = wave_sum(o * o); if ((d & 63) == 0) red[d >> 6] = ss; __syncthreads(); ss = red[0] + red[1];
-  MIX[(size_t)t * 1024 + h * 128 + d] = f2bf(o * rsqrtf(ss * (1.0f / 128.0f) + EPS) * onw[h * 128 + d]);
-}
-__global__ __launch_bounds__(128) void n_attn(const bf16_t* Q, const bf16_t* KB, const bf16_t* VT, bf16_t* MIX, LayerP lp) {
-  const int t = blockIdx.x, h = blockIdx.y, tid = threadIdx.x, b = t >> 11, s = t & 2047, nk = ((s >> 6) + 1) * 64;
-  __shared__ float sq[128]; __shared__ float p1[2048]; __shared__ float p2[2048]; __shared__ float red[4];
-  const float lam = compute_lam(lp);
-  sq[tid] = bf2f(Q[(size_t)t * 512 + h * 128 + tid]); __syncthreads();
-  float l1 = 0.f, l2 = 0.f;
-  for (int key = tid; key < nk; key += 128) { const bf16_t* kp = KB + (size_t)(b * 2048 + key) * 512 + h * 128; float s1 = 0.f, s2 = 0.f;
-    for (int d = 0; d < 64; ++d) { s1 += sq[d] * bf2f(kp[d]); s2 += sq[64 + d] * bf2f(kp[64 + d]); }
-    const float e1 = exp2f(s1), e2 = exp2f(s2); p1[key] = e1; p2[key] = e2; l1 += e1; l2 += e2; }
-  l1 = wave_sum(l1); l2 = wave_sum(l2); if ((tid & 63) == 0) { red[(tid >> 6) * 2] = l1; red[(tid >> 6) * 2 + 1] = l2; } __syncthreads();
-  l1 = red[0] + red[2]; l2 = red[1] + red[3]; __syncthreads();
-  const bf16_t* vp = VT + (size_t)(h * 128 + tid) * T_TOK + b * 2048; float o1 = 0.f, o2 = 0.f;
-  for (int key = 0; key < nk; ++key) { const float v = bf2f(vp[(key & ~15) + permpos16(key & 15)]); o1 += p1[key] * v; o2 += p2[key] * v; }
-  const float o = o1 / l1 - lam * o2 / l2;
-  float ss = wave_sum(o * o); if ((tid & 63) == 0) red[tid >> 6] = ss; __syncthreads(); ss = red[0] + red[1];
-  MIX[(size_t)t * 1024 + 512 + h * 128 + tid] = f2bf(o * rsqrtf(ss * (1.0f / 128.0f) + EPS) * lp.diff_norm_w[tid] * (1.0f - lp.lambda_init));
-}
-__global__ __launch_bounds__(256) void n_resid(const float* TMP, int col0, const float* base, float* X, bf16_t* XB) {
-  const size_t gid = (size_t)blockIdx.x * 256 + threadIdx.x; const int t = (int)(gid >> 8), c = (int)(gid & 255);
-  const size_t o = (size_t)t * DM + col0 + c; const float v = base[o] + TMP[gid]; X[o] = v; XB[o] = f2bf(v);
-}
-__global__ __launch_bounds__(256) void n_postD(const float* G, const float* Up, int col0, const float* cw, const float* cb, bf16_t* F) {
-  const size_t gid = (size_t)blockIdx.x * 256 + threadIdx.x; const int t = (int)(gid >> 8), c = (int)(gid & 255), s = t & 2047, cc = col0 + c;
-  float g = cw[2 * DFF + cc] * G[gid] + cb[cc];
-  if (s >= 1) g += cw[DFF + cc] * G[gid - 256];
-  if (s >= 2) g += cw[cc] * G[gid - 512];
-  const float f = g / (1.0f + expf(-g)) * Up[gid];
-  F[(size_t)t * DFF + cc] = f2bf(f);
-}
-
 
 namespace pg8 {
 #define PG8_LAS __attribute__((address_space(3)))
@@ -243,7 +126,7 @@
             PG8_STAGE(PG8_SB(1, 1), b3 + hstep, voffB);
             PG8_WAIT_V(6); PG8_BAR; PG8_MMA(1, 1, At, B1); PG8_BAR;
         }
-        if constexpr (!Epi::AFTER_DRAIN) { E(acc, cur, wr, wc, fr, fq); if constexpr (Epi::TWICE) { asm volatile("" ::: "memory"); E(acc, cur, wr, wc, fr, fq); } S.done(cur); }
+        if constexpr (!Epi::AFTER_DRAIN) { if (!Epi::TWICE || (ui & 1)) E(acc, cur, wr, wc, fr, fq); S.done(cur); }
         if (!has_next) break;
 #pragma unroll
         for (int a = 0; a < 2; ++a)
@@ -283,6 +166,9 @@
 #ifndef EN_MASK
 #define EN_MASK 0x7f
 #endif
+#ifndef PROBE_EPI_ACE
+#define PROBE_EPI_ACE 0
+#endif
 #ifndef PROBE_EPI_D
 #define PROBE_EPI_D 0
 #endif
@@ -303,7 +189,11 @@
   const float m = v * (q * e);
   return v < 0.f ? m : v - m;
 }
-DI float rs1024(float ss) { return rsqrtf(ss * (1.0f / 1024.0f) + EPS); }
+typedef unsigned long long u64;
+DI float fx2f(u64 v) { return (float)v * (1.0f / 1048576.0f); }
+DI u64 f2fx(float v) { return (u64)(v * 1048576.0f + 0.5f); }
+DI void fx_add(u64* p, float v) { __hip_atomic_fetch_add(p, f2fx(v), __ATOMIC_RELAXED, __HIP_MEMORY_SCOPE_AGENT); }
+DI float rs1024(u64 ss) { return rsqrtf(fx2f(ss) * (1.0f / 1024.0f) + EPS); }
 
 struct MParams { const float* in[21]; float* out; unsigned char* ws; int ph_lo, ph_hi; };
 struct LP {
@@ -348,13 +238,13 @@
 DI void prologue(const MParams& p) {
   const int tidp = tid_opaque(); const int gtid = blockIdx.x * 512 + tidp, gsz = gridDim.x * 512;
   unsigned char* ws = p.ws;
-  { const int gw = gtid >> 6, nw = gsz >> 6, lane = threadIdx.x & 63; bf16_t* XB = (bf16_t*)(ws + OFF_XB); float* SS1 = (float*)(ws + OFF_SS1);
+  { const int gw = gtid >> 6, nw = gsz >> 6, lane = threadIdx.x & 63; bf16_t* XB = (bf16_t*)(ws + OFF_XB); u64* SS1 = (u64*)(ws + OFF_SS1);
     for (int row = gw; row < T_TOK; row += nw) { const float* xp = p.in[0] + (size_t)row * DM; float s = 0.f;
 #pragma unroll
       for (int i = 0; i < 4; ++i) { const f32x4 v = *(const f32x4*)(xp + i * 256 + lane * 4); s += v[0] * v[0] + v[1] * v[1] + v[2] * v[2] + v[3] * v[3];
         u32x2_t w; w.x = pk2(v[0], v[1]); w.y = pk2(v[2], v[3]); *(u32x2_t*)(XB + (size_t)row * DM + i * 256 + lane * 4) = w; }
-      s = wave_sum(s); if (lane == 0) SS1[row] = s; } }
-  { float* SSV = (float*)(ws + OFF_SSV); for (int i = gtid; i < T_TOK * 4; i += gsz) SSV[i] = 0.f; }
+      s = wave_sum(s); if (lane == 0) SS1[row] = f2fx(s); } }
+  { u64* SSV = (u64*)(ws + OFF_SSV); for (int i = gtid; i < T_TOK * 4; i += gsz) SSV[i] = 0ull; }
   { unsigned* bw = (unsigned*)(ws + OFF_BAR); for (int i = gtid; i < 3456; i += gsz) bw[i] = 0u; }
   for (int l = 0; l < NLAYER; ++l) {
     const LP lp = make_lp(p, l);
@@ -371,43 +261,75 @@
   }
 }
 
+struct DupOrder : pg8::StaticOrder {
+  __device__ bool next(int i, Unit& u) const { return pg8::StaticOrder::next(i >> 1, u); }
+};
 struct EpiResid {
-  static constexpr bool PERM = false, AFTER_DRAIN = false, TWICE = false;
-  const float* base; float* X; bf16_t* XB; float* SS;
+  static constexpr bool PERM = false, AFTER_DRAIN = false, TWICE = (PROBE_EPI_ACE != 0);
+  const float* base32; float* out32; bf16_t* XB; u64* SS;
   DI void operator()(const f32x4 (&acc)[2][2][4][2], const Unit& u, int wr, int wc, int fr, int fq) const {
     const int row0 = u.pm * 256 + wr * 64 + fr, col0 = u.pn * 256 + wc * 32 + 4 * fq;
-    f32x4 nb[2][2];
-#pragma unroll
-    for (int bj = 0; bj < 2; ++bj)
-#pragma unroll
-      for (int n = 0; n < 2; ++n) nb[bj][n] = *(const f32x4*)(base + (size_t)row0 * DM + col0 + bj * 128 + n * 16);
-#pragma unroll
-    for (int g = 0; g < 8; ++g) { const int ai = g >> 2, m = g & 3; const int row = row0 + ai * 128 + m * 16; const size_t ro = (size_t)row * DM + col0; float ss = 0.f;
-      f32x4 cbv[2][2];
+    if (base32) {
+      f32x4 nb[2][2];
 #pragma unroll
       for (int bj = 0; bj < 2; ++bj)
 #pragma unroll
-        for (int n = 0; n < 2; ++n) cbv[bj][n] = nb[bj][n];
-      if (g < 7) { const int r2 = row0 + ((g + 1) >> 2) * 128 + ((g + 1) & 3) * 16;
+        for (int n = 0; n < 2; ++n) nb[bj][n] = *(const f32x4*)(base32 + (size_t)row0 * DM + col0 + bj * 128 + n * 16);
+#pragma unroll
+      for (int g = 0; g < 8; ++g) { const int ai = g >> 2, m = g & 3; const int row = row0 + ai * 128 + m * 16; const size_t ro = (size_t)row * DM + col0; float ss = 0.f;
+        f32x4 cbv[2][2];
 #pragma unroll
         for (int bj = 0; bj < 2; ++bj)
 #pragma unroll
-          for (int n = 0; n < 2; ++n) nb[bj][n] = *(const f32x4*)(base + (size_t)r2 * DM + col0 + bj * 128 + n * 16); }
+          for (int n = 0; n < 2; ++n) cbv[bj][n] = nb[bj][n];
+        if (g < 7) { const int r2 = row0 + ((g + 1) >> 2) * 128 + ((g + 1) & 3) * 16;
+#pragma unroll
+          for (int bj = 0; bj < 2; ++bj)
+#pragma unroll
+            for (int n = 0; n < 2; ++n) nb[bj][n] = *(const f32x4*)(base32 + (size_t)r2 * DM + col0 + bj * 128 + n * 16); }
+#pragma unroll
+        for (int bj = 0; bj < 2; ++bj)
+#pragma unroll
+          for (int n = 0; n < 2; ++n) { const size_t o = ro + bj * 128 + n * 16; const f32x4 v = acc[ai][bj][m][n] + cbv[bj][n];
+            u32x2_t w; w.x = pk2(v[0], v[1]); w.y = pk2(v[2], v[3]); *(u32x2_t*)(XB + o) = w; ss += (v[0] * v[0] + v[1] * v[1]) + (v[2] * v[2] + v[3] * v[3]); }
+        ss += __shfl_xor(ss, 16); ss += __shfl_xor(ss, 32); if (fq == 0) fx_add(SS + row, ss);
+        asm volatile("" ::: "memory"); }
+    } else {
+      u32x2_t nb[2][2];
 #pragma unroll
       for (int bj = 0; bj < 2; ++bj)
 #pragma unroll
-        for (int n = 0; n < 2; ++n) { const size_t o = ro + bj * 128 + n * 16; const f32x4 v = acc[ai][bj][m][n] + cbv[bj][n]; *(f32x4*)(X + o) = v;
-          u32x2_t w; w.x = pk2(v[0], v[1]); w.y = pk2(v[2], v[3]); *(u32x2_t*)(XB + o) = w; ss += (v[0] * v[0] + v[1] * v[1]) + (v[2] * v[2] + v[3] * v[3]); }
-      ss += __shfl_xor(ss, 16); ss += __shfl_xor(ss, 32); if (fq == 0) unsafeAtomicAdd(SS + row, ss);
-      asm volatile("" ::: "memory"); }
+        for (int n = 0; n < 2; ++n) nb[bj][n] = *(const u32x2_t*)(XB + (size_t)row0 * DM + col0 + bj * 128 + n * 16);
+#pragma unroll
+      for (int g = 0; g < 8; ++g) { const int ai = g >> 2, m = g & 3; const int row = row0 + ai * 128 + m * 16; const size_t ro = (size_t)row * DM + col0; float ss = 0.f;
+        u32x2_t cbv[2][2];
+#pragma unroll
+        for (int bj = 0; bj < 2; ++bj)
+#pragma unroll
+          for (int n = 0; n < 2; ++n) cbv[bj][n] = nb[bj][n];
+        if (g < 7) { const int r2 = row0 + ((g + 1) >> 2) * 128 + ((g + 1) & 3) * 16;
+#pragma unroll
+          for (int bj = 0; bj < 2; ++bj)
+#pragma unroll
+            for (int n = 0; n < 2; ++n) nb[bj][n] = *(const u32x2_t*)(XB + (size_t)r2 * DM + col0 + bj * 128 + n * 16); }
+#pragma unroll
+        for (int bj = 0; bj < 2; ++bj)
+#pragma unroll
+          for (int n = 0; n < 2; ++n) { const size_t o = ro + bj * 128 + n * 16; const u32x2_t c = cbv[bj][n];
+            const f32x4 v = acc[ai][bj][m][n] + (f32x4){bflo(c.x), bfhi(c.x), bflo(c.y), bfhi(c.y)};
+            if (out32) *(f32x4*)(out32 + o) = v;
+            else { u32x2_t w; w.x = pk2(v[0], v[1]); w.y = pk2(v[2], v[3]); *(u32x2_t*)(XB + o) = w; ss += (v[0] * v[0] + v[1] * v[1]) + (v[2] * v[2] + v[3] * v[3]); } }
+        if (!out32) { ss += __shfl_xor(ss, 16); ss += __shfl_xor(ss, 32); if (fq == 0) fx_add(SS + row, ss); }
+        asm volatile("" ::: "memory"); }
+    }
   }
 };
 struct EpiA1 {
-  static constexpr bool PERM = false, AFTER_DRAIN = false, TWICE = false;
-  const float* SS1; bf16_t *U, *Q, *KB; const float *qw, *kw;
+  static constexpr bool PERM = false, AFTER_DRAIN = false, TWICE = (PROBE_EPI_ACE != 0);
+  const u64* SS1; bf16_t *U, *Q, *KB; const float *qw, *kw;
   DI void operator()(const f32x4 (&acc)[2][2][4][2], const Unit& u, int wr, int wc, int fr, int fq) const {
     const int row0 = u.pm * 256 + wr * 64 + fr, lc0 = wc * 64 + 8 * fq, region = u.pn >> 1;
-    float rsv[8];
+    u64 rsv[8];
 #pragma unroll
     for (int g = 0; g < 8; ++g) rsv[g] = SS1[row0 + (g >> 2) * 128 + (g & 3) * 16];
     if (region == 0) {
@@ -440,15 +362,15 @@
   }
 };
 struct EpiA2 {
-  static constexpr bool PERM = false, AFTER_DRAIN = false, TWICE = false;
-  const float* SS1; bf16_t *GVT, *VT; float* SSV;
+  static constexpr bool PERM = false, AFTER_DRAIN = false, TWICE = (PROBE_EPI_ACE != 0);
+  const u64* SS1; bf16_t *GVT, *VT; u64* SSV;
   DI void operator()(const f32x4 (&acc)[2][2][4][2], const Unit& u, int wr, int wc, int fr, int fq) const {
     const int colbase = u.pn * 256 + wc * 32;
     f32x4 rs[2][2];
 #pragma unroll
     for (int bj = 0; bj < 2; ++bj)
 #pragma unroll
-      for (int n = 0; n < 2; ++n) { const f32x4 s = *(const f32x4*)(SS1 + colbase + bj * 128 + n * 16 + 4 * fq); rs[bj][n] = (f32x4){rs1024(s[0]), rs1024(s[1]), rs1024(s[2]), rs1024(s[3])}; }
+      for (int n = 0; n < 2; ++n) { const u64* sp = SS1 + colbase + bj * 128 + n * 16 + 4 * fq; rs[bj][n] = (f32x4){rs1024(sp[0]), rs1024(sp[1]), rs1024(sp[2]), rs1024(sp[3])}; }
     if (u.pm < 2) {
 #pragma unroll
       for (int ai = 0; ai < 2; ++ai) { const int head = 2 * u.pm + ai;
@@ -464,7 +386,7 @@
             for (int e = 0; e < 4; ++e) { float s = sq[e]; s += __shfl_xor(s, 1); s += __shfl_xor(s, 2); s += __shfl_xor(s, 4); s += __shfl_xor(s, 8); sq[e] = s; }
             if (fr == 0) {
 #pragma unroll
-              for (int e = 0; e < 4; ++e) unsafeAtomicAdd(SSV + (size_t)(tok + e) * 4 + head, sq[e]); }
+              for (int e = 0; e < 4; ++e) fx_add(SSV + (size_t)(tok + e) * 4 + head, sq[e]); }
             asm volatile("" ::: "memory"); } }
     } else {
 #pragma unroll
@@ -481,12 +403,12 @@
 };
 struct EpiD {
   static constexpr bool PERM = false, AFTER_DRAIN = false, TWICE = (PROBE_EPI_D != 0);
-  const float* SS2; const float *cw, *cb; bf16_t* F; float *GB, *PB, *UB;
+  const u64* SS2; const float *cw, *cb; bf16_t* F; float *GB, *PB, *UB;
   DI void operator()(const f32x4 (&acc)[2][2][4][2], const Unit& u, int wr, int wc, int fr, int fq) const {
     const int cbase = u.pn * 128 + wc * 32 + 8 * fq;
     const int src1 = fq * 16 + ((fr + 15) & 15), src2 = fq * 16 + ((fr + 14) & 15);
     const int rb0 = u.pm * 256 + wr * 64;
-    float rsv[8]; f32x4 w0[2], w1[2], w2[2], bb[2];
+    u64 rsv[8]; f32x4 w0[2], w1[2], w2[2], bb[2];
 #pragma unroll
     for (int g = 0; g < 8; ++g) rsv[g] = SS2[rb0 + (g >> 2) * 128 + (g & 3) * 16 + fr];
 #pragma unroll
@@ -548,12 +470,12 @@
 }
 
 DI void spatial_phase(const LP& lp, unsigned char* ws, LAS unsigned char* lds) {
-  const bf16_t *U = (const bf16_t*)(ws + OFF_U), *GVT = (const bf16_t*)(ws + OFF_GVT); const float* SSV = (const float*)(ws + OFF_SSV); bf16_t* MIX = (bf16_t*)(ws + OFF_MIX);
+  const bf16_t *U = (const bf16_t*)(ws + OFF_U), *GVT = (const bf16_t*)(ws + OFF_GVT); const u64* SSV = (const u64*)(ws + OFF_SSV); bf16_t* MIX = (bf16_t*)(ws + OFF_MIX);
   LAS float* sr = (LAS float*)lds;
   const int tid = tid_opaque(), lane = tid & 63, w = __builtin_amdgcn_readfirstlane(tid >> 6), l15 = lane & 15, kq = lane >> 4;
   for (int it = blockIdx.x; it < 1024; it += gridDim.x) {
     const int h = it & 3, tok0 = (it >> 2) * 128;
-    if (tid < 128) sr[tid] = rsqrtf(SSV[(size_t)(tok0 + tid) * 4 + h] * (1.0f / 128.0f) + EPS);
+    if (tid < 128) sr[tid] = rsqrtf(fx2f(SSV[(size_t)(tok0 + tid) * 4 + h]) * (1.0f / 128.0f) + EPS);
     __syncthreads();
     const int i0 = 16 * w, nks = (w < 4) ? 2 : 4, irow = tok0 + i0 + l15;
     bf16x8 yf[4];
@@ -765,28 +687,43 @@
     __syncthreads();
 }
 
-DI void zero_f32(float* p, int n) { for (int i = blockIdx.x * 512 + tid_opaque(); i < n; i += gridDim.x * 512) p[i] = 0.f; }
-
+DI void zero_u64(u64* p, int n) { for (int i = blockIdx.x * 512 + tid_opaque(); i < n; i += gridDim.x * 512) p[i] = 0ull; }
+
+#if PROBE_EPI_ACE
+typedef DupOrder OrderACE;
+#else
+typedef pg8::StaticOrder OrderACE;
+#endif
 DI void phaseA(const MParams& p, int l, LAS unsigned char* lds) {
-  unsigned char* ws = p.ws; const bf16_t* XB = (const bf16_t*)(ws + OFF_XB); const bf16_t* WinT = (const bf16_t*)(ws + OFF_W + (size_t)l * W_STRIDE + WO_IN); const float* SS1 = (const float*)(ws + OFF_SS1);
-  zero_f32((float*)(ws + OFF_SS2), T_TOK);
-  { pg8::Gemm g{XB, WinT, T_TOK, 1536, DM}; pg8::StaticOrder S; S.init(T_TOK, 1536, gridDim.x, blockIdx.x);
-    EpiA1 E{SS1, (bf16_t*)(ws + OFF_U), (bf16_t*)(ws + OFF_Q), (bf16_t*)(ws + OFF_KB), p.in[7] + l * 64, p.in[8] + l * 64}; pg8::gemm_phase<EpiA1, pg8::StaticOrder>(lds, g, S, E); }
-  { pg8::Gemm g{WinT + (size_t)1536 * DM, XB, 1024, T_TOK, DM}; pg8::StaticOrder S; S.init(1024, T_TOK, gridDim.x, blockIdx.x);
-    EpiA2 E{SS1, (bf16_t*)(ws + OFF_GVT), (bf16_t*)(ws + OFF_VT), (float*)(ws + OFF_SSV)}; pg8::gemm_phase<EpiA2, pg8::StaticOrder>(lds, g, S, E); }
+  unsigned char* ws = p.ws; const bf16_t* XB = (const bf16_t*)(ws + OFF_XB); const bf16_t* WinT = (const bf16_t*)(ws + OFF_W + (size_t)l * W_STRIDE + WO_IN); const u64* SS1 = (const u64*)(ws + OFF_SS1);
+  zero_u64((u64*)(ws + OFF_SS2), T_TOK);
+  { pg8::Gemm g{XB, WinT, T_TOK, 1536, DM}; OrderACE S; S.init(T_TOK, 1536, gridDim.x, blockIdx.x);
+    EpiA1 E{SS1, (bf16_t*)(ws + OFF_U), (bf16_t*)(ws + OFF_Q), (bf16_t*)(ws + OFF_KB), p.in[7] + l * 64, p.in[8] + l * 64}; pg8::gemm_phase<EpiA1, OrderACE>(lds, g, S, E); }
+  { pg8::Gemm g{WinT + (size_t)1536 * DM, XB, 1024, T_TOK, DM}; OrderACE S; S.init(1024, T_TOK, gridDim.x, blockIdx.x);
+    EpiA2 E{SS1, (bf16_t*)(ws + OFF_GVT), (bf16_t*)(ws + OFF_VT), (u64*)(ws + OFF_SSV)}; pg8::gemm_phase<EpiA2, OrderACE>(lds, g, S, E); }
 }
 DI void phaseCE(const MParams& p, int l, bool isC, LAS unsigned char* lds) {
   unsigned char* ws = p.ws; const unsigned char* wb = ws + OFF_W + (size_t)l * W_STRIDE;
-  if (isC) zero_f32((float*)(ws + OFF_SS1), T_TOK);
-  pg8::Gemm g{(const bf16_t*)(ws + (isC ? OFF_MIX : OFF_F)), (const bf16_t*)(wb + (isC ? WO_OUT : WO_DN)), T_TOK, DM, isC ? DM : DFF}; pg8::StaticOrder S; S.init(T_TOK, DM, gridDim.x, blockIdx.x);
-  EpiResid E{(isC && l == 0) ? p.in[0] : p.out, p.out, (bf16_t*)(ws + OFF_XB), (float*)(ws + (isC ? OFF_SS2 : OFF_SS1))}; pg8::gemm_phase<EpiResid, pg8::StaticOrder>(lds, g, S, E);
+  if (isC) zero_u64((u64*)(ws + OFF_SS1), T_TOK);
+  pg8::Gemm g{(const bf16_t*)(ws + (isC ? OFF_MIX : OFF_F)), (const bf16_t*)(wb + (isC ? WO_OUT : WO_DN)), T_TOK, DM, isC ? DM : DFF}; OrderACE S; S.init(T_TOK, DM, gridDim.x, blockIdx.x);
+  EpiResid E{(isC && l == 0) ? p.in[0] : nullptr, (!isC && l == NLAYER - 1) ? p.out : nullptr, (bf16_t*)(ws + OFF_XB), (u64*)(ws + (isC ? OFF_SS2 : OFF_SS1))}; pg8::gemm_phase<EpiResid, OrderACE>(lds, g, S, E);
 }
 DI void phaseD(const MParams& p, int l, LAS unsigned char* lds) {
   unsigned char* ws = p.ws;
-  zero_f32((float*)(ws + OFF_SSV), T_TOK * 4);
-  pg8::Gemm g{(const bf16_t*)(ws + OFF_XB), (const bf16_t*)(ws + OFF_W + (size_t)l * W_STRIDE + WO_GU), T_TOK, 2 * DFF, DM}; pg8::StaticOrder S; S.init(T_TOK, 2 * DFF, gridDim.x, blockIdx.x);
-  EpiD E{(const float*)(ws + OFF_SS2), p.in[18] + (size_t)l * 3 * DFF, p.in[19] + (size_t)l * DFF, (bf16_t*)(ws + OFF_F), (float*)(ws + OFF_GB), (float*)(ws + OFF_PB), (float*)(ws + OFF_UB)};
+  zero_u64((u64*)(ws + OFF_SSV), T_TOK * 4);
+  pg8::Gemm g{(const bf16_t*)(ws + OFF_XB), (const bf16_t*)(ws + OFF_W + (size_t)l * W_STRIDE + WO_GU), T_TOK, 2 * DFF, DM};
+#if PROBE_EPI_D
+  DupOrder S;
+#else
+  pg8::StaticOrder S;
+#endif
+  S.init(T_TOK, 2 * DFF, gridDim.x, blockIdx.x);
+  EpiD E{(const u64*)(ws + OFF_SS2), p.in[18] + (size_t)l * 3 * DFF, p.in[19] + (size_t)l * DFF, (bf16_t*)(ws + OFF_F), (float*)(ws + OFF_GB), (float*)(ws + OFF_PB), (float*)(ws + OFF_UB)};
+#if PROBE_EPI_D
+  pg8::gemm_phase<EpiD, DupOrder>(lds, g, S, E);
+#else
   pg8::gemm_phase<EpiD, pg8::StaticOrder>(lds, g, S, E);
+#endif
 }
 
 __global__ void __launch_bounds__(512) k_run(MParams p) {
@@ -817,86 +754,18 @@
   }
 }
 
-#ifndef OPT_MASK
-#define OPT_MASK 0x7f
-#endif
-static void launch_opt(const MParams& base, int ph_lo, int ph_hi, hipStream_t st) {
-  MParams a = base; a.ph_lo = ph_lo; a.ph_hi = ph_hi;
-  hipLaunchKernelGGL(k_run, dim3(256), dim3(512), LDS_BYTES, st, a);
-}
-static void run_layer(const Params& p, const MParams& mp, int l, hipStream_t st) {
-  const LayerP& lp = p.L[l]; unsigned char* ws = p.ws;
-  bf16_t *XB = (bf16_t*)(ws + OFF_XB), *U = (bf16_t*)(ws + OFF_U), *Q = (bf16_t*)(ws + OFF_Q), *KB = (bf16_t*)(ws + OFF_KB), *GVT = (bf16_t*)(ws + OFF_GVT), *VT = (bf16_t*)(ws + OFF_VT), *MIX = (bf16_t*)(ws + OFF_MIX), *F = (bf16_t*)(ws + OFF_F);
-  float *SS1 = (float*)(ws + OFF_SS1), *SS2 = (float*)(ws + OFF_SS2), *SSV = (float*)(ws + OFF_SSV), *TMP1 = (float*)(ws + OFF_TMP1), *TMP2 = (float*)(ws + OFF_TMP2);
-  const float* base = (l == 0) ? p.x : p.out; const int ph0 = 1 + 6 * l;
-  if (OPT_MASK & 1) { hipMemsetAsync(SSV, 0, T_TOK * 16, st); launch_opt(mp, ph0, ph0 + 1, st); }
-  else {
-    for (int s = 0; s < 10; ++s) {
-      n_gemm<<<dim3(4, T_TOK / 64), 256, 0, st>>>(XB, DM, lp.w_in, INW, s * 256, DM, lp.norm_attn_w, SS1, TMP1, 256);
-      n_postA<<<T_TOK * 4 / 256, 256, 0, st>>>(TMP1, s, U, Q, KB, GVT, VT, lp.q_norm_w, lp.k_norm_w);
-    }
-    n_ssv<<<T_TOK * 4 / 256, 256, 0, st>>>(GVT, SSV);
-  }
-  if (OPT_MASK & 2) launch_opt(mp, ph0 + 1, ph0 + 2, st);
-  else {
-    n_spatial<<<dim3(T_TOK, 4), 128, 0, st>>>(U, GVT, SSV, lp.sp_w, lp.sp_b, lp.v_norm_w, lp.out_norm_w, MIX);
-    n_attn<<<dim3(T_TOK, 4), 128, 0, st>>>(Q, KB, VT, MIX, lp);
-  }
-  if (OPT_MASK & 4) { hipMemsetAsync(SS2, 0, T_TOK * 4, st); launch_opt(mp, ph0 + 2, ph0 + 3, st); }
-  else {
-    for (int s = 0; s < 4; ++s) {
-      n_gemm<<<dim3(4, T_TOK / 64), 256, 0, st>>>(MIX, DM, lp.w_out, DM, s * 256, DM, nullptr, nullptr, TMP1, 256);
-      n_resid<<<T_TOK, 256, 0, st>>>(TMP1, s * 256, base, p.out, XB);
-    }
-    n_rowss<<<T_TOK / 4, 256, 0, st>>>(p.out, SS2);
-  }
-  if (OPT_MASK & 8) { launch_opt(mp, ph0 + 3, ph0 + 4, st); launch_opt(mp, ph0 + 4, ph0 + 5, st); }
-  else {
-    for (int s = 0; s < 11; ++s) {
-      n_gemm<<<dim3(4, T_TOK / 64), 256, 0, st>>>(XB, DM, lp.w_gate, DFF, s * 256, DM, lp.norm_ffn_w, SS2, TMP1, 256);
-      n_gemm<<<dim3(4, T_TOK / 64), 256, 0, st>>>(XB, DM, lp.w_up, DFF, s * 256, DM, lp.norm_ffn_w, SS2, TMP2, 256);
-      n_postD<<<T_TOK, 256, 0, st>>>(TMP1, TMP2, s * 256, lp.conv_w, lp.conv_b, F);
-    }
-  }
-  if (OPT_MASK & 32) { hipMemsetAsync(SS1, 0, T_TOK * 4, st); launch_opt(mp, ph0 + 5, ph0 + 6, st); }
-  else {
-    for (int s = 0; s < 4; ++s) {
-      n_gemm<<<dim3(4, T_TOK / 64), 256, 0, st>>>(F, DFF, lp.w_down, DM, s * 256, DFF, nullptr, nullptr, TMP1, 256);
-      n_resid<<<T_TOK, 256, 0, st>>>(TMP1, s * 256, p.out, p.out, XB);
-    }
-    n_rowss<<<T_TOK / 4, 256, 0, st>>>(p.out, SS1);
-  }
-}
-
 extern "C" void kernel_launch(void* const* d_in, const int* in_sizes, int n_in, void* d_out, int out_size, void* d_ws, size_t ws_size, hipStream_t stream) {
-  static int inited = 0;
-  if (!inited) { hipFuncSetAttribute((const void*)k_run, hipFuncAttributeMaxDynamicSharedMemorySize, LDS_BYTES); inited = 1; }
+  static int grid_blocks = 0;
+  if (!grid_blocks) {
+    (void)hipFuncSetAttribute((const void*)k_run, hipFuncAttributeMaxDynamicSharedMemorySize, LDS_BYTES);
+    int dev = 0, cus = 0, per_cu = 0; (void)hipGetDevice(&dev); (void)hipDeviceGetAttribute(&cus, hipDeviceAttributeMultiprocessorCount, dev);
+    (void)hipOccupancyMaxActiveBlocksPerMultiprocessor(&per_cu, (const void*)k_run, 512, LDS_BYTES); if (per_cu < 1) per_cu = 1;
+    grid_blocks = cus * per_cu; if (grid_blocks > 256) grid_blocks = 256;
+  }
   MParams mp; memset(&mp, 0, sizeof(mp));
   for (int i = 0; i < 21; ++i) mp.in[i] = (const float*)d_in[i];
-  mp.out = (float*)d_out; mp.ws = (unsigned char*)d_ws;
-  if (OPT_MASK == 0x7f) {
-    static int grid_blocks = 0;
-    if (!grid_blocks) { int dev = 0, cus = 0, per_cu = 0; hipGetDevice(&dev); hipDeviceGetAttribute(&cus, hipDeviceAttributeMultiprocessorCount, dev);
-      hipOccupancyMaxActiveBlocksPerMultiprocessor(&per_cu, (const void*)k_run, 512, LDS_BYTES); if (per_cu < 1) per_cu = 1; grid_blocks = cus * per_cu; if (grid_blocks > 256) grid_blocks = 256; }
-    mp.ph_lo = 0; mp.ph_hi = 1 + 6 * NLAYER;
-    void* args[] = {&mp};
-    hipError_t e = hipLaunchCooperativeKernel((const void*)k_run, dim3(grid_blocks), dim3(512), args, LDS_BYTES, stream);
-    if (e != hipSuccess) fprintf(stderr, "cooperative launch failed: %s (grid %d)\n", hipGetErrorString(e), grid_blocks);
-    return;
-  }
-  Params p; memset(&p, 0, sizeof(p));
-  p.x = (const float*)d_in[0]; p.out = (float*)d_out; p.ws = (unsigned char*)d_ws;
-  for (int l = 0; l < NLAYER; ++l) {
-    LayerP& L = p.L[l];
-    L.norm_attn_w = (const float*)d_in[1] + (size_t)l * DM; L.w_in = (const float*)d_in[2] + (size_t)l * DM * INW; L.v_norm_w = (const float*)d_in[3] + (size_t)l * 512;
-    L.sp_w = (const float*)d_in[4] + (size_t)l * 4 * 128 * 128; L.sp_b = (const float*)d_in[5] + (size_t)l * 512; L.out_norm_w = (const float*)d_in[6] + (size_t)l * 512;
-    L.q_norm_w = (const float*)d_in[7] + (size_t)l * 64; L.k_norm_w = (const float*)d_in[8] + (size_t)l * 64;
-    L.lq1 = (const float*)d_in[9] + (size_t)l * 64; L.lk1 = (const float*)d_in[10] + (size_t)l * 64; L.lq2 = (const float*)d_in[11] + (size_t)l * 64; L.lk2 = (const float*)d_in[12] + (size_t)l * 64;
-    L.diff_norm_w = (const float*)d_in[13] + (size_t)l * 128; L.w_out = (const float*)d_in[14] + (size_t)l * DM * DM; L.norm_ffn_w = (const float*)d_in[15] + (size_t)l * DM;
-    L.w_gate = (const float*)d_in[16] + (size_t)l * DM * DFF; L.w_up = (const float*)d_in[17] + (size_t)l * DM * DFF; L.conv_w = (const float*)d_in[18] + (size_t)l * 3 * DFF;
-    L.conv_b = (const float*)d_in[19] + (size_t)l * DFF; L.w_down = (const float*)d_in[20] + (size_t)l * DFF * DM;
-    L.lambda_init = (float)(0.8 - 0.6 * exp(-0.3 * (double)(l + 1)));
-  }
-  launch_opt(mp, 0, 1, stream);
-  for (int l = 0; l < NLAYER; ++l) run_layer(p, mp, l, stream);
-}
+  mp.out = (float*)d_out; mp.ws = (unsigned char*)d_ws; mp.ph_lo = 0; mp.ph_hi = 1 + 6 * NLAYER;
+  void* args[] = {&mp};
+  hipError_t e = hipLaunchCooperativeKernel((const void*)k_run, dim3(grid_blocks), dim3(512), args, LDS_BYTES, stream);
+  if (e != hipSuccess) fprintf(stderr, "cooperative launch failed: %s (grid %d)\n", hipGetErrorString(e), grid_blocks);
+}
```

After: 4.672 ms. -3.9%, faster.
